# Performance work log

Measured on AMD Instinct MI355X. Metric: run time of the kernel, lower is better.

Reference implementation:

```python
"""Hybrid diffusion / flow-matching backbone: 4 layers of parallel head groups
(bidirectional RG-LRU | windowed GQA with sinks | bidirectional Mamba-2 SSD)
over a context prefix plus latent tokens, adaLN-modulated.

Inputs:  x (BATCH, SEQ, D_MODEL) latent tokens, c (BATCH, D_MODEL) conditioning,
         ctx (BATCH, CTX_LEN, D_MODEL) context tokens, c_ctx (D_MODEL,) context modulation,
         plus per-layer parameters stacked on a leading DEPTH axis.
Output:  (BATCH, SEQ, D_MODEL) latent stream after DEPTH layers.
"""
import jax, jax.numpy as jnp
from jax import lax
import numpy as np

D_MODEL = 2048
BATCH = 8
SEQ = 2048
DEPTH = 4

GRID_W = 64
CTX_LEN = 256
EPS = 1e-6

CONV_W = 4
CONV_LEFT = 2

LRU_WIDTH = D_MODEL // 2
LRU_BLOCKS = 16
LRU_BLOCK = LRU_WIDTH // LRU_BLOCKS
LRU_C = 8.0

HEAD_DIM = 128
ATT_HEADS = D_MODEL // 256
ATT_KV_HEADS = 2
ATT_GROUP = ATT_HEADS // ATT_KV_HEADS
ATT_WIDTH = ATT_HEADS * HEAD_DIM
KV_WIDTH = ATT_KV_HEADS * HEAD_DIM
WINDOW = 128
ATT_BLOCK = 128
ROPE_THETA = 10000.0

SSD_WIDTH = D_MODEL // 2
SSD_HEAD_DIM = 64
SSD_HEADS = SSD_WIDTH // SSD_HEAD_DIM
SSD_GROUPS = 2
SSD_HPG = SSD_HEADS // SSD_GROUPS
SSD_STATE = 128
SSD_CHUNK = 128
SSD_BC = SSD_GROUPS * SSD_STATE
SSD_CONV_CH = SSD_WIDTH + 2 * SSD_BC

MIX_WIDTH = LRU_WIDTH + ATT_WIDTH + SSD_WIDTH
IN_SIZES = (LRU_WIDTH, LRU_WIDTH, ATT_WIDTH, KV_WIDTH, KV_WIDTH, ATT_WIDTH, SSD_CONV_CH, SSD_WIDTH, SSD_HEADS)
IN_WIDTH = sum(IN_SIZES)


def rmsnorm(x, w):
    xf = x.astype(jnp.float32)
    y = xf * lax.rsqrt(jnp.mean(xf * xf, axis=-1, keepdims=True) + EPS)
    return (y * w.astype(jnp.float32)).astype(x.dtype)


def modulation(cond, ada_w, ada_b):
    m = jax.nn.silu(cond) @ ada_w + ada_b
    return jnp.split(m, 3, axis=-1)


def split_cols(p):
    idx, acc = [], 0
    for s in IN_SIZES[:-1]:
        acc += s
        idx.append(acc)
    return jnp.split(p, idx, axis=-1)


def dwconv_centred(x, w, b):
    ch = x.shape[-1]
    y = lax.conv_general_dilated(x, w[:, None, :], window_strides=(1,),
                                 padding=[(CONV_LEFT, CONV_W - 1 - CONV_LEFT)],
                                 dimension_numbers=('NWC', 'WIO', 'NWC'),
                                 feature_group_count=ch)
    return y + b


def maybe_flip(t, rev):
    return jnp.flip(t, axis=1) if rev else t


def rope_2d(n_lat):
    rows = n_lat // GRID_W
    row = jnp.repeat(jnp.arange(rows), GRID_W).astype(jnp.float32)
    col = jnp.tile(jnp.arange(GRID_W), rows).astype(jnp.float32)
    n_freq = HEAD_DIM // 4
    inv = ROPE_THETA ** (-jnp.arange(n_freq, dtype=jnp.float32) / n_freq)
    ang = jnp.concatenate([row[:, None] * inv, col[:, None] * inv], axis=-1)
    return jnp.cos(ang), jnp.sin(ang)


def apply_rope(x, cos, sin):
    x1, x2 = jnp.split(x, 2, axis=-1)
    c = cos[None, :, None, :].astype(x.dtype)
    s = sin[None, :, None, :].astype(x.dtype)
    return jnp.concatenate([x1 * c - x2 * s, x1 * s + x2 * c], axis=-1)


def linear_scan(a, b, reverse):
    def combine(l, r):
        al, bl = l
        ar, br = r
        return al * ar, ar * bl + br
    _, h = lax.associative_scan(combine, (a, b), axis=1, reverse=reverse)
    return h


def rglru_scan(xc, w_a, b_a, w_x, b_x, lam, h0, reverse):
    bsz, L, W = xc.shape
    xf = xc.astype(jnp.float32)
    xb = xf.reshape(bsz, L, LRU_BLOCKS, LRU_BLOCK)
    r = jax.nn.sigmoid(jnp.einsum('blhi,hij->blhj', xb, w_a.astype(jnp.float32)).reshape(bsz, L, W) + b_a)
    i = jax.nn.sigmoid(jnp.einsum('blhi,hij->blhj', xb, w_x.astype(jnp.float32)).reshape(bsz, L, W) + b_x)
    log_a = -LRU_C * r * jax.nn.softplus(-lam.astype(jnp.float32))
    a = jnp.exp(log_a)
    b = jnp.sqrt(-jnp.expm1(2.0 * log_a)) * (i * xf)
    first = L - 1 if reverse else 0
    b = b.at[:, first].add(a[:, first] * h0)
    h = linear_scan(a, b, reverse)
    h_last = h[:, 0] if reverse else h[:, -1]
    return h, h_last


def rglru_mixer(xc, xl, conv_w, conv_b, ga_w, ga_b, gx_w, gx_b, lam):
    xc = dwconv_centred(xc, conv_w, conv_b)
    xl = dwconv_centred(xl, conv_w, conv_b)
    bsz = xl.shape[0]
    outs_c, outs_l = [], []
    for d, rev in enumerate((False, True)):
        h0 = jnp.zeros((bsz, LRU_WIDTH), jnp.float32)
        h_c, hc_last = rglru_scan(xc, ga_w[d], ga_b[d], gx_w[d], gx_b[d], lam[d], h0, rev)
        h_l, _ = rglru_scan(xl, ga_w[d], ga_b[d], gx_w[d], gx_b[d], lam[d], hc_last, rev)
        outs_c.append(h_c)
        outs_l.append(h_l)
    return (outs_c[0] + outs_c[1]).astype(xc.dtype), (outs_l[0] + outs_l[1]).astype(xl.dtype)


def window_attention(qc, kc, vc, ql, kl, vl, sink):
    bsz, S = ql.shape[:2]
    C = kc.shape[1]
    nb = S // ATT_BLOCK
    scale = HEAD_DIM ** -0.5
    sink_f = sink.astype(jnp.float32).reshape(ATT_KV_HEADS, ATT_GROUP)
    qb = ql.reshape(bsz, nb, ATT_BLOCK, ATT_KV_HEADS, ATT_GROUP, HEAD_DIM)
    pad = ((0, 0), (ATT_BLOCK, ATT_BLOCK), (0, 0), (0, 0))
    kp = jnp.pad(kl, pad).reshape(bsz, nb + 2, ATT_BLOCK, ATT_KV_HEADS, HEAD_DIM)
    vp = jnp.pad(vl, pad).reshape(bsz, nb + 2, ATT_BLOCK, ATT_KV_HEADS, HEAD_DIM)
    kb = jnp.concatenate([kp[:, :-2], kp[:, 1:-1], kp[:, 2:]], axis=2)
    vb = jnp.concatenate([vp[:, :-2], vp[:, 1:-1], vp[:, 2:]], axis=2)
    s_lat = jnp.einsum('bnqkgd,bnjkd->bnkgqj', qb, kb).astype(jnp.float32) * scale
    s_ctx = jnp.einsum('bnqkgd,bckd->bnkgqc', qb, kc).astype(jnp.float32) * scale
    qpos = jnp.arange(nb)[:, None] * ATT_BLOCK + jnp.arange(ATT_BLOCK)[None]
    kpos = jnp.arange(nb)[:, None] * ATT_BLOCK - ATT_BLOCK + jnp.arange(3 * ATT_BLOCK)[None]
    rel = qpos[:, :, None] - kpos[:, None, :]
    valid = (jnp.abs(rel) <= WINDOW) & (kpos[:, None, :] >= 0) & (kpos[:, None, :] < S)
    s_lat = jnp.where(valid[None, :, None, None], s_lat, -jnp.inf)
    sink_l = jnp.broadcast_to(sink_f[None, None, :, :, None, None], s_lat.shape[:-1] + (1,))
    p = jax.nn.softmax(jnp.concatenate([s_lat, s_ctx, sink_l], axis=-1), axis=-1)
    nk = 3 * ATT_BLOCK
    p_lat = p[..., :nk].astype(vl.dtype)
    p_ctx = p[..., nk:nk + C].astype(vl.dtype)
    o_l = jnp.einsum('bnkgqj,bnjkd->bnqkgd', p_lat, vb) + jnp.einsum('bnkgqc,bckd->bnqkgd', p_ctx, vc)
    o_l = o_l.reshape(bsz, S, ATT_WIDTH)
    qcg = qc.reshape(bsz, C, ATT_KV_HEADS, ATT_GROUP, HEAD_DIM)
    s_cc = jnp.einsum('bqkgd,bckd->bkgqc', qcg, kc).astype(jnp.float32) * scale
    sink_c = jnp.broadcast_to(sink_f[None, :, :, None, None], s_cc.shape[:-1] + (1,))
    pc = jax.nn.softmax(jnp.concatenate([s_cc, sink_c], axis=-1), axis=-1)[..., :C].astype(vc.dtype)
    o_c = jnp.einsum('bkgqc,bckd->bqkgd', pc, vc).reshape(bsz, C, ATT_WIDTH)
    return o_c, o_l


def ssd_chunked(x, dt, A, Bm, Cm, h0):
    bsz, L = x.shape[:2]
    Q = SSD_CHUNK
    nc = L // Q
    G, R = SSD_GROUPS, SSD_HPG
    x = x.astype(jnp.float32).reshape(bsz, nc, Q, G, R, SSD_HEAD_DIM)
    dt = dt.reshape(bsz, nc, Q, G, R)
    Bm = Bm.astype(jnp.float32).reshape(bsz, nc, Q, G, SSD_STATE)
    Cm = Cm.astype(jnp.float32).reshape(bsz, nc, Q, G, SSD_STATE)
    Acs = jnp.cumsum(dt * A.reshape(G, R), axis=2)
    A_last = Acs[:, :, -1]
    seg = Acs[:, :, :, None] - Acs[:, :, None, :]
    tril = jnp.tril(jnp.ones((Q, Q), bool))[:, :, None, None]
    decay = jnp.exp(jnp.where(tril, seg, -jnp.inf))
    CB = jnp.einsum('bcign,bcjgn->bcijg', Cm, Bm)
    Wm = CB[..., None] * decay * dt[:, :, None]
    y_diag = jnp.einsum('bcijgr,bcjgrp->bcigrp', Wm, x)
    w_state = jnp.exp(A_last[:, :, None] - Acs) * dt
    states = jnp.einsum('bcjgn,bcjgrp->bcgrpn', Bm, x * w_state[..., None])
    def step(h, inp):
        dec, st = inp
        return jnp.exp(dec)[..., None, None] * h + st, h
    h_final, h_in = lax.scan(step, h0, (jnp.moveaxis(A_last, 1, 0), jnp.moveaxis(states, 1, 0)))
    h_in = jnp.moveaxis(h_in, 0, 1)
    y_off = jnp.einsum('bcign,bcgrpn->bcigrp', Cm, h_in) * jnp.exp(Acs)[..., None]
    y = (y_diag + y_off).reshape(bsz, L, SSD_HEADS, SSD_HEAD_DIM)
    return y, h_final


def ssd_prep(xbc, conv_w, conv_b):
    xbc = jax.nn.silu(dwconv_centred(xbc, conv_w, conv_b))
    xs, Bm, Cm = jnp.split(xbc, [SSD_WIDTH, SSD_WIDTH + SSD_BC], axis=-1)
    bsz, L = xs.shape[:2]
    return (xs.reshape(bsz, L, SSD_HEADS, SSD_HEAD_DIM),
            Bm.reshape(bsz, L, SSD_GROUPS, SSD_STATE),
            Cm.reshape(bsz, L, SSD_GROUPS, SSD_STATE))


def ssd_mixer(xbc_c, z_c, dt_c, xbc_l, z_l, dt_l, conv_w, conv_b, dt_bias, A_log, D_skip, norm_w):
    xc, Bc, Cc = ssd_prep(xbc_c, conv_w, conv_b)
    xl, Bl, Cl = ssd_prep(xbc_l, conv_w, conv_b)
    bsz = xl.shape[0]
    Df = D_skip.astype(jnp.float32)[:, None]
    y_c = Df * xc.astype(jnp.float32)
    y_l = Df * xl.astype(jnp.float32)
    for d, rev in enumerate((False, True)):
        A = -jnp.exp(A_log[d].astype(jnp.float32))
        dtc = jax.nn.softplus(dt_c.astype(jnp.float32) + dt_bias[d])
        dtl = jax.nn.softplus(dt_l.astype(jnp.float32) + dt_bias[d])
        h0 = jnp.zeros((bsz, SSD_GROUPS, SSD_HPG, SSD_HEAD_DIM, SSD_STATE), jnp.float32)
        yc_d, hc = ssd_chunked(maybe_flip(xc, rev), maybe_flip(dtc, rev), A,
                               maybe_flip(Bc, rev), maybe_flip(Cc, rev), h0)
        yl_d, _ = ssd_chunked(maybe_flip(xl, rev), maybe_flip(dtl, rev), A,
                              maybe_flip(Bl, rev), maybe_flip(Cl, rev), hc)
        y_c = y_c + maybe_flip(yc_d, rev)
        y_l = y_l + maybe_flip(yl_d, rev)
    y_c = y_c.reshape(bsz, -1, SSD_WIDTH).astype(xbc_c.dtype)
    y_l = y_l.reshape(bsz, -1, SSD_WIDTH).astype(xbc_l.dtype)
    return rmsnorm(y_c * jax.nn.silu(z_c), norm_w), rmsnorm(y_l * jax.nn.silu(z_l), norm_w)


def hybrid_layer(ctx_h, x, c, c_ctx, cos, sin, update_ctx,
                 norm_w, ada_w, ada_b, w_in,
                 lru_conv_w, lru_conv_b, lru_ga_w, lru_ga_b, lru_gx_w, lru_gx_b, lru_lambda,
                 att_q_norm, att_k_norm, att_sink,
                 ssd_conv_w, ssd_conv_b, ssd_dt_bias, ssd_A_log, ssd_D, ssd_norm_w, w_out):
    bsz, S = x.shape[:2]
    C = ctx_h.shape[1]
    shift_l, scale_l, gate_l = modulation(c, ada_w, ada_b)
    shift_c, scale_c, gate_c = modulation(c_ctx, ada_w, ada_b)
    u_l = rmsnorm(x, norm_w) * (1.0 + scale_l[:, None]) + shift_l[:, None]
    u_c = rmsnorm(ctx_h, norm_w) * (1.0 + scale_c) + shift_c
    lx_c, lg_c, q_c, k_c, v_c, ag_c, xbc_c, z_c, dt_c = split_cols(u_c @ w_in)
    lx_l, lg_l, q_l, k_l, v_l, ag_l, xbc_l, z_l, dt_l = split_cols(u_l @ w_in)
    lru_c, lru_l = rglru_mixer(lx_c, lx_l, lru_conv_w, lru_conv_b, lru_ga_w, lru_ga_b,
                               lru_gx_w, lru_gx_b, lru_lambda)
    qc = rmsnorm(q_c.reshape(bsz, C, ATT_HEADS, HEAD_DIM), att_q_norm)
    kc = rmsnorm(k_c.reshape(bsz, C, ATT_KV_HEADS, HEAD_DIM), att_k_norm)
    vc = v_c.reshape(bsz, C, ATT_KV_HEADS, HEAD_DIM)
    ql = apply_rope(rmsnorm(q_l.reshape(bsz, S, ATT_HEADS, HEAD_DIM), att_q_norm), cos, sin)
    kl = apply_rope(rmsnorm(k_l.reshape(bsz, S, ATT_KV_HEADS, HEAD_DIM), att_k_norm), cos, sin)
    vl = v_l.reshape(bsz, S, ATT_KV_HEADS, HEAD_DIM)
    att_c, att_l = window_attention(qc, kc, vc, ql, kl, vl, att_sink)
    ssd_c, ssd_l = ssd_mixer(xbc_c, z_c, dt_c, xbc_l, z_l, dt_l, ssd_conv_w, ssd_conv_b,
                             ssd_dt_bias, ssd_A_log, ssd_D, ssd_norm_w)
    mix_l = jnp.concatenate([lru_l * jax.nn.silu(lg_l), att_l * jax.nn.silu(ag_l), ssd_l], axis=-1)
    x_new = x + gate_l[:, None] * (mix_l @ w_out)
    if update_ctx:
        mix_c = jnp.concatenate([lru_c * jax.nn.silu(lg_c), att_c * jax.nn.silu(ag_c), ssd_c], axis=-1)
        ctx_h = ctx_h + gate_c * (mix_c @ w_out)
    return ctx_h, x_new


def setup_inputs(seed: int = 0) -> dict:
    key = jax.random.key(seed)
    ks = jax.random.split(key, 28)
    f32 = jnp.float32
    nrm = lambda k, shape, s: jax.random.normal(k, shape, f32) * s
    a0 = jax.random.uniform(ks[14], (DEPTH, 2, LRU_WIDTH), f32, 0.9, 0.999)
    s_gate = a0 ** (1.0 / LRU_C)
    lru_lambda = jnp.log(s_gate) - jnp.log1p(-s_gate)
    dt0 = jnp.exp(jax.random.uniform(ks[19], (DEPTH, 2, SSD_HEADS), f32, np.log(1e-3), np.log(1e-1)))
    ssd_dt_bias = dt0 + jnp.log(-jnp.expm1(-dt0))
    ssd_A_log = jnp.log(jax.random.uniform(ks[20], (DEPTH, 2, SSD_HEADS), f32, 1.0, 16.0))
    return {
        'x': nrm(ks[0], (BATCH, SEQ, D_MODEL), 1.0),
        'c': nrm(ks[1], (BATCH, D_MODEL), 1.0),
        'ctx': nrm(ks[2], (BATCH, CTX_LEN, D_MODEL), 1.0),
        'c_ctx': nrm(ks[3], (D_MODEL,), 1.0),
        'norm_w': 1.0 + nrm(ks[4], (DEPTH, D_MODEL), 0.02),
        'ada_w': nrm(ks[5], (DEPTH, D_MODEL, 3 * D_MODEL), 0.5 * D_MODEL ** -0.5),
        'ada_b': nrm(ks[6], (DEPTH, 3 * D_MODEL), 0.01),
        'w_in': nrm(ks[7], (DEPTH, D_MODEL, IN_WIDTH), D_MODEL ** -0.5),
        'lru_conv_w': nrm(ks[8], (DEPTH, CONV_W, LRU_WIDTH), CONV_W ** -0.5),
        'lru_conv_b': nrm(ks[9], (DEPTH, LRU_WIDTH), 0.01),
        'lru_ga_w': nrm(ks[10], (DEPTH, 2, LRU_BLOCKS, LRU_BLOCK, LRU_BLOCK), LRU_BLOCK ** -0.5),
        'lru_ga_b': nrm(ks[11], (DEPTH, 2, LRU_WIDTH), 0.01),
        'lru_gx_w': nrm(ks[12], (DEPTH, 2, LRU_BLOCKS, LRU_BLOCK, LRU_BLOCK), LRU_BLOCK ** -0.5),
        'lru_gx_b': nrm(ks[13], (DEPTH, 2, LRU_WIDTH), 0.01),
        'lru_lambda': lru_lambda,
        'att_q_norm': 1.0 + nrm(ks[15], (DEPTH, HEAD_DIM), 0.02),
        'att_k_norm': 1.0 + nrm(ks[16], (DEPTH, HEAD_DIM), 0.02),
        'att_sink': nrm(ks[17], (DEPTH, ATT_HEADS), 0.5),
        'ssd_conv_w': nrm(ks[18], (DEPTH, CONV_W, SSD_CONV_CH), CONV_W ** -0.5),
        'ssd_conv_b': nrm(ks[21], (DEPTH, SSD_CONV_CH), 0.01),
        'ssd_dt_bias': ssd_dt_bias,
        'ssd_A_log': ssd_A_log,
        'ssd_D': 1.0 + nrm(ks[22], (DEPTH, SSD_HEADS), 0.1),
        'ssd_norm_w': 1.0 + nrm(ks[23], (DEPTH, SSD_WIDTH), 0.02),
        'w_out': nrm(ks[24], (DEPTH, MIX_WIDTH, D_MODEL), MIX_WIDTH ** -0.5),
    }


def reference(x, c, ctx, c_ctx, norm_w, ada_w, ada_b, w_in,
              lru_conv_w, lru_conv_b, lru_ga_w, lru_ga_b, lru_gx_w, lru_gx_b, lru_lambda,
              att_q_norm, att_k_norm, att_sink,
              ssd_conv_w, ssd_conv_b, ssd_dt_bias, ssd_A_log, ssd_D, ssd_norm_w, w_out):
    cos, sin = rope_2d(x.shape[1])
    ctx_h = ctx
    for l in range(DEPTH):
        ctx_h, x = hybrid_layer(
            ctx_h, x, c, c_ctx, cos, sin, l < DEPTH - 1,
            norm_w[l], ada_w[l], ada_b[l], w_in[l],
            lru_conv_w[l], lru_conv_b[l], lru_ga_w[l], lru_ga_b[l], lru_gx_w[l], lru_gx_b[l], lru_lambda[l],
            att_q_norm[l], att_k_norm[l], att_sink[l],
            ssd_conv_w[l], ssd_conv_b[l], ssd_dt_bias[l], ssd_A_log[l], ssd_D[l], ssd_norm_w[l], w_out[l])
    return x
```

## Files before the change

### kernel.hip

```cpp
#include <hip/hip_runtime.h>
#include <hip/hip_cooperative_groups.h>
#include <cstdio>
#include <cstdint>
namespace cg = cooperative_groups;
#define DUP_X1A 0
#define DUP_X1B 0
#define DUP_ATT 0
#define DUP_X3A 0
#define DUP_X3B 0
#define DUP_G1 0
#define DUP_P0 0
#define DUP_NORM 0
#define DUP_SYNC 0
#define DUP_E1 0
#define DUP_SWEEP 0
#define DUP_STATES 0
#define DUP_FINAL 0
#define DUP_X1Q 0
#define DUP_ATTQ 0
#define DUP_X3Q 0

__device__ __forceinline__ int tidx() { int t = (int)threadIdx.x; asm volatile("" : "+v"(t)); return t; }

namespace pg8 {
#define PG8_LAS __attribute__((address_space(3)))
typedef unsigned short bf16_t;
typedef short bf16x8 __attribute__((ext_vector_type(8)));
typedef float f32x4 __attribute__((ext_vector_type(4)));
typedef unsigned u32x4 __attribute__((ext_vector_type(4)));
constexpr int BM = 256, BK = 64, HALF = 128, HTB = HALF * BK * 2  , STAGE_BYTES = 8 * HTB, NXCD = 8, WGM = 8;

__host__ __device__ __forceinline__ int lds_byte(int r, int c) { const int st = (r >> 4) * 2 + (c >> 5), rr = r & 15, cc = c & 31, ob = rr * 64 + cc * 2; return st * 1024 + (ob ^ (((ob >> 9) & 1) << 5)); }
__host__ __device__ __forceinline__ void stage_rc(int b, int& R, int& C) { const int st = b / 1024, sb = b % 1024, swz = sb ^ (((sb >> 9) & 1) << 5); R = (st >> 1) * 16 + swz / 64; C = (st & 1) * 32 + (swz % 64) / 2; }
__host__ __device__ __forceinline__ int perm32(int rho) { const int n = rho >> 4, i = rho & 15; return 8 * (i >> 2) + 4 * n + (i & 3); }

struct Unit { int pm, pn; };
struct Gemm { const bf16_t* A; const bf16_t* Bt; int M, N, K; };

struct Order {
    int nM, nN, nwg, G, c, skipctx;
    __device__ void init(int nM_, int nN_, int G_, int c_, int skip_) { nM = nM_; nN = nN_; nwg = nM * nN; G = G_; c = c_; skipctx = skip_; }
    __device__ bool next(int i, Unit& u) const {
        const long L = (long)i * G + c; if (L >= nwg) return false;
        int wgid = (int)L; { const int q = nwg / NXCD, r = nwg % NXCD, xcd = wgid % NXCD, off = wgid / NXCD; wgid = (xcd < r ? xcd * (q + 1) : r * (q + 1) + (xcd - r) * q) + off; }
        const int nig = WGM * nN, gid = wgid / nig, fm = gid * WGM, gsz = (nM - fm) < WGM ? (nM - fm) : WGM;
        int pm = fm + ((wgid % nig) % gsz); u.pn = (wgid % nig) / gsz;
        if (skipctx) pm = (pm >> 3) * 9 + 1 + (pm & 7);
        u.pm = pm; return true;
    }
    __device__ __forceinline__ void a_ready(const Unit&) const {}
    __device__ __forceinline__ void done(const Unit&) const {}
};
typedef __bf16 bf16x2_t __attribute__((ext_vector_type(2)));
typedef float f32x2_t __attribute__((ext_vector_type(2)));
__device__ __forceinline__ unsigned cvt_pk_bf16(float lo, float hi) { f32x2_t v = {lo, hi}; bf16x2_t b = __builtin_convertvector(v, bf16x2_t); return __builtin_bit_cast(unsigned, b); }

template <class Epi, class Sched>
__device__ __forceinline__ void gemm_phase(PG8_LAS unsigned char* lds, const Gemm g, const Sched& S, const Epi& E) {
    const int tid = tidx(), wid = __builtin_amdgcn_readfirstlane(tid >> 6), lane = tid & 63, wr = wid >> 2, wc = wid & 3, fr = lane & 15, fq = lane >> 4;
    const int K = g.K, nt = K / BK;
    unsigned voffA[2], voffB[2];
#pragma unroll
    for (int i = 0; i < 2; ++i) { int R, C; stage_rc(tid * 16 + i * 8192, R, C); const int Rb = Epi::PERM ? ((R & ~31) + perm32(R & 31)) : R;
        voffA[i] = (unsigned)(R * K + C) * 2u; voffB[i] = (unsigned)(Rb * K + C) * 2u; }
    const size_t kstep = (size_t)(BK * 2);
    const size_t hstep = (size_t)HALF * K * 2;
    const size_t tstep = 2 * hstep;
    const unsigned ldsw = (unsigned)wid * 1024u;
    const int aoff = lds_byte(wr * 64 + fr, fq * 8), boff = lds_byte(wc * 32 + fr, fq * 8);
#define PG8_SA(b, h) (((b) * 2 + (h)) * HTB)
#define PG8_SB(b, h) ((4 + (b) * 2 + (h)) * HTB)
#define PG8_STAGE(bufoff, gbase, voff) do { _Pragma("unroll") for (int _i = 0; _i < 2; ++_i) \
        __builtin_amdgcn_global_load_lds((const unsigned*)((const char*)(gbase) + (voff)[_i]), (PG8_LAS unsigned*)(lds + (bufoff) + ldsw + _i * 8192), 16, 0, 0); } while (0)
#define PG8_LDA(dst, b, h) do { _Pragma("unroll") for (int m = 0; m < 4; ++m) _Pragma("unroll") for (int k = 0; k < 2; ++k) dst[m][k] = *(const PG8_LAS bf16x8*)(lds + PG8_SA(b, h) + aoff + m * 2048 + k * 1024); } while (0)
#define PG8_LDB(dst, b, h) do { _Pragma("unroll") for (int n = 0; n < 2; ++n) _Pragma("unroll") for (int k = 0; k < 2; ++k) dst[n][k] = *(const PG8_LAS bf16x8*)(lds + PG8_SB(b, h) + boff + n * 2048 + k * 1024); } while (0)
#define PG8_MMA(ai, bj, At, Bt) do { __builtin_amdgcn_s_setprio(1); _Pragma("unroll") for (int m = 0; m < 4; ++m) _Pragma("unroll") for (int n = 0; n < 2; ++n) _Pragma("unroll") for (int k = 0; k < 2; ++k) \
        acc[ai][bj][m][n] = __builtin_amdgcn_mfma_f32_16x16x32_bf16(Bt[n][k], At[m][k], acc[ai][bj][m][n], 0, 0, 0); __builtin_amdgcn_s_setprio(0); } while (0)
#define PG8_WAIT_V(n) asm volatile("s_waitcnt vmcnt(" #n ")" ::: "memory")
#define PG8_WAIT_L(n) asm volatile("s_waitcnt lgkmcnt(" #n ")" ::: "memory")
#define PG8_BAR __builtin_amdgcn_s_barrier()
#define PG8_SCHED __builtin_amdgcn_sched_barrier(0)
    Unit cur, nxt; int ui = 0;
    if (!S.next(0, cur)) return;
    f32x4 acc[2][2][4][2];
#pragma unroll
    for (int a = 0; a < 2; ++a)
#pragma unroll
        for (int b = 0; b < 2; ++b)
#pragma unroll
            for (int m = 0; m < 4; ++m)
#pragma unroll
                for (int n = 0; n < 2; ++n) acc[a][b][m][n] = (f32x4){0.f, 0.f, 0.f, 0.f};
    bf16x8 At[4][2], B0[2][2], B1[2][2];
    const char* cA = (const char*)g.A + (size_t)cur.pm * tstep; const char* cB = (const char*)g.Bt + (size_t)cur.pn * tstep;
    S.a_ready(cur);
    PG8_STAGE(PG8_SB(0, 0), cB, voffB); PG8_STAGE(PG8_SA(0, 0), cA, voffA); PG8_STAGE(PG8_SB(0, 1), cB + hstep, voffB); PG8_STAGE(PG8_SA(0, 1), cA + hstep, voffA);
    if (wr == 1) PG8_BAR;
    PG8_WAIT_V(4); PG8_BAR;
    PG8_STAGE(PG8_SB(1, 0), cB + kstep, voffB); PG8_STAGE(PG8_SA(1, 0), cA + kstep, voffA); PG8_STAGE(PG8_SB(1, 1), cB + hstep + kstep, voffB);
    PG8_WAIT_V(6); PG8_BAR;
    for (;;) {
        const bool has_next = S.next(ui + 1, nxt);
        const char* nA = has_next ? (const char*)g.A + (size_t)nxt.pm * tstep : cA; const char* nB = has_next ? (const char*)g.Bt + (size_t)nxt.pn * tstep : cB;
        for (int t = 0; t < nt; t += 2) {
            const bool last = (t == nt - 2);
            const char* a1 = cA + (size_t)(t + 1) * kstep;
            const char* a2 = last ? nA : cA + (size_t)(t + 2) * kstep; const char* b2 = last ? nB : cB + (size_t)(t + 2) * kstep;
            const char* a3 = a2 + kstep; const char* b3 = b2 + kstep;
            if (last && has_next) S.a_ready(nxt);
            PG8_LDB(B0, 0, 0); PG8_SCHED; PG8_LDA(At, 0, 0); PG8_STAGE(PG8_SA(1, 1), a1 + hstep, voffA);
            PG8_WAIT_L(8); PG8_BAR; PG8_WAIT_L(0); PG8_MMA(0, 0, At, B0); PG8_BAR; PG8_SCHED;
            PG8_LDB(B1, 0, 1); PG8_STAGE(PG8_SB(0, 0), b2, voffB);
            PG8_BAR; PG8_WAIT_L(0); PG8_MMA(0, 1, At, B1); PG8_BAR;
            PG8_LDA(At, 0, 1); PG8_STAGE(PG8_SA(0, 0), a2, voffA);
            PG8_BAR; PG8_WAIT_L(0); PG8_MMA(1, 0, At, B0); PG8_BAR; PG8_SCHED;
            PG8_STAGE(PG8_SB(0, 1), b2 + hstep, voffB);
            PG8_WAIT_V(6); PG8_BAR; PG8_MMA(1, 1, At, B1); PG8_BAR;
            PG8_LDB(B0, 1, 0); PG8_SCHED; PG8_LDA(At, 1, 0); PG8_STAGE(PG8_SA(0, 1), a2 + hstep, voffA);
            PG8_WAIT_L(8); PG8_BAR; PG8_WAIT_L(0); PG8_MMA(0, 0, At, B0); PG8_BAR; PG8_SCHED;
            PG8_LDB(B1, 1, 1); PG8_STAGE(PG8_SB(1, 0), b3, voffB);
            PG8_BAR; PG8_WAIT_L(0); PG8_MMA(0, 1, At, B1); PG8_BAR;
            PG8_LDA(At, 1, 1); PG8_STAGE(PG8_SA(1, 0), a3, voffA);
            PG8_BAR; PG8_WAIT_L(0); PG8_MMA(1, 0, At, B0); PG8_BAR; PG8_SCHED;
            PG8_STAGE(PG8_SB(1, 1), b3 + hstep, voffB);
            PG8_WAIT_V(6); PG8_BAR; PG8_MMA(1, 1, At, B1); PG8_BAR;
        }
        if constexpr (!Epi::AFTER_DRAIN) { E(acc, cur, wr, wc, fr, fq); S.done(cur); }
        if (!has_next) break;
#pragma unroll
        for (int a = 0; a < 2; ++a)
#pragma unroll
            for (int b = 0; b < 2; ++b)
#pragma unroll
                for (int m = 0; m < 4; ++m)
#pragma unroll
                    for (int n = 0; n < 2; ++n) acc[a][b][m][n] = (f32x4){0.f, 0.f, 0.f, 0.f};
        cur = nxt; cA = nA; cB = nB; ++ui;
    }
    PG8_WAIT_V(0);
    if (wr == 0) PG8_BAR;
    PG8_BAR;
    if constexpr (Epi::AFTER_DRAIN) { E.fused(acc, cur, wr, wc, fr, fq, lds, wid, lane); S.done(cur); }
#undef PG8_SA
#undef PG8_SB
#undef PG8_STAGE
#undef PG8_LDA
#undef PG8_LDB
#undef PG8_MMA
#undef PG8_WAIT_V
#undef PG8_WAIT_L
#undef PG8_BAR
#undef PG8_SCHED
}
}

using pg8::bf16_t; using pg8::bf16x8; using pg8::f32x4; using pg8::cvt_pk_bf16;
typedef float f32x16 __attribute__((ext_vector_type(16)));
typedef float f32x8 __attribute__((ext_vector_type(8)));
typedef unsigned u32x2 __attribute__((ext_vector_type(2)));
typedef unsigned u32x4 __attribute__((ext_vector_type(4)));

constexpr int DM = 2048, TPB = 2304, NTOK = 18432, LDP = 7424, MIXW = 3072, NCH = 18;
constexpr int C_LX = 0, C_LG = 1024, C_Q = 2048, C_K = 3072, C_V = 3328, C_AG = 3584, C_XBC = 4608, C_Z = 6144, C_DT = 7168;
constexpr size_t SZ_WTIN = (size_t)4 * 7424 * 2048 * 2, SZ_WTOUT = (size_t)4 * 2048 * 3072 * 2, SZ_MOD = (size_t)4 * 9 * 6144 * 4, SZ_U = (size_t)NTOK * 2048 * 2,
                 SZ_P = (size_t)NTOK * LDP * 2, SZ_MIX = (size_t)NTOK * MIXW * 2, SZ_XB = (size_t)NTOK * 2048 * 4, SZ_ST = (size_t)8 * 2 * 18 * 16 * 8192 * 2,
                 SZ_AL = (size_t)8 * 2 * 18 * 16 * 4, SZ_SUM = (size_t)8 * 2 * 18 * 1024 * 4;
constexpr size_t OFF_WTIN = 0, OFF_WTOUT = OFF_WTIN + SZ_WTIN, OFF_MOD = OFF_WTOUT + SZ_WTOUT, OFF_U = OFF_MOD + SZ_MOD, OFF_P = OFF_U + SZ_U, OFF_MIX = OFF_P + SZ_P,
                 OFF_XB = OFF_MIX + SZ_MIX, OFF_ST = OFF_XB + SZ_XB, OFF_AL = OFF_ST + SZ_ST, OFF_SUMA = OFF_AL + SZ_AL, OFF_SUMB = OFF_SUMA + SZ_SUM, OFF_BAR = OFF_SUMB + SZ_SUM, OFF_SBC = OFF_BAR + 32768, OFF_SBT = OFF_SBC + (size_t)NTOK * 512 * 2, OFF_DTA = OFF_SBT + (size_t)8 * 18 * 2 * 16384 * 2,
                 OFF_ACS = OFF_DTA + (size_t)NTOK * 32 * 4, OFF_HINL = OFF_ACS + (size_t)NTOK * 32 * 4, OFF_GW = OFF_HINL + SZ_SUM, OFF_DTP = OFF_GW + (size_t)4 * 16 * 16384 * 2, WS_END = OFF_DTP + (size_t)NTOK * 16 * 4;
constexpr size_t OFF_LXC = OFF_U, OFF_SXT = OFF_U + (size_t)NTOK * 1024 * 2;
constexpr int LDS_BYTES = 131072 + 16;

struct Params {
    const float *x, *c, *ctx, *c_ctx, *norm_w, *ada_w, *ada_b, *w_in, *lru_conv_w, *lru_conv_b, *lru_ga_w, *lru_ga_b, *lru_gx_w, *lru_gx_b, *lru_lambda,
        *att_q_norm, *att_k_norm, *att_sink, *ssd_conv_w, *ssd_conv_b, *ssd_dt_bias, *ssd_A_log, *ssd_D, *ssd_norm_w, *w_out;
    float* out;
    unsigned char* ws;
};
#define WS_WTIN(p) ((bf16_t*)((p).ws + OFF_WTIN))
#define WS_WTOUT(p) ((bf16_t*)((p).ws + OFF_WTOUT))
#define WS_MOD(p) ((float*)((p).ws + OFF_MOD))
#define WS_U(p) ((bf16_t*)((p).ws + OFF_U))
#define WS_P(p) ((bf16_t*)((p).ws + OFF_P))
#define WS_MIX(p) ((bf16_t*)((p).ws + OFF_MIX))
#define WS_XB(p) ((float*)((p).ws + OFF_XB))
#define WS_ST(p) ((bf16_t*)((p).ws + OFF_ST))
#define WS_AL(p) ((float*)((p).ws + OFF_AL))
#define WS_SUMA(p) ((float*)((p).ws + OFF_SUMA))
#define WS_SUMB(p) ((float*)((p).ws + OFF_SUMB))
#define WS_LXC(p) ((bf16_t*)((p).ws + OFF_LXC))
#define WS_SXT(p) ((bf16_t*)((p).ws + OFF_SXT))
#define WS_SBC(p) ((bf16_t*)((p).ws + OFF_SBC))
#define WS_SBT(p) ((bf16_t*)((p).ws + OFF_SBT))
#define WS_DTA(p) ((float*)((p).ws + OFF_DTA))
#define WS_ACS(p) ((float*)((p).ws + OFF_ACS))
#define WS_HINL(p) ((float*)((p).ws + OFF_HINL))
#define WS_GW(p) ((bf16_t*)((p).ws + OFF_GW))
#define WS_DTP(p) ((float*)((p).ws + OFF_DTP))

__device__ __forceinline__ float bf2f(bf16_t v) { return __uint_as_float(((unsigned)v) << 16); }
__device__ __forceinline__ bf16_t f2bf(float f) { return (bf16_t)(cvt_pk_bf16(f, 0.f) & 0xffffu); }
__device__ __forceinline__ float siluf(float v) { return v * __builtin_amdgcn_rcpf(1.f + __expf(-v)); }
__device__ __forceinline__ float sigmf(float v) { return __builtin_amdgcn_rcpf(1.f + __expf(-v)); }
__device__ __forceinline__ float softplusf(float v) { return v > 20.f ? v : log1pf(__expf(v)); }
__device__ __forceinline__ float wave_sum(float v) {
#pragma unroll
    for (int o = 1; o < 64; o <<= 1) v += __shfl_xor(v, o);
    return v;
}
__device__ __forceinline__ f32x8 unpack8(const u32x4 w) {
    f32x8 f;
    f[0] = __uint_as_float(w.x << 16); f[1] = __uint_as_float(w.x & 0xffff0000u); f[2] = __uint_as_float(w.y << 16); f[3] = __uint_as_float(w.y & 0xffff0000u);
    f[4] = __uint_as_float(w.z << 16); f[5] = __uint_as_float(w.z & 0xffff0000u); f[6] = __uint_as_float(w.w << 16); f[7] = __uint_as_float(w.w & 0xffff0000u);
    return f;
}
__device__ __forceinline__ u32x4 pack8(const f32x8 f) { u32x4 w; w.x = cvt_pk_bf16(f[0], f[1]); w.y = cvt_pk_bf16(f[2], f[3]); w.z = cvt_pk_bf16(f[4], f[5]); w.w = cvt_pk_bf16(f[6], f[7]); return w; }
__device__ __forceinline__ int chunk_at(int d, int pos) { return d == 0 ? pos : (pos < 2 ? 1 - pos : 19 - pos); }
__device__ __forceinline__ int pos_of(int d, int c) { return d == 0 ? c : (c < 2 ? 1 - c : 19 - c); }
__device__ __forceinline__ int rowmap32(int reg, int lane) { return (reg & 3) + 8 * (reg >> 2) + 4 * (lane >> 5); }

template <int K> __device__ __forceinline__ void mm32(f32x16& acc, const bf16_t* A, int lda, const bf16_t* B, int ldb, int lane) {
    const bf16_t* pa = A + (lane & 31) * lda + 8 * (lane >> 5);
    const bf16_t* pb = B + (lane & 31) * ldb + 8 * (lane >> 5);
#pragma unroll
    for (int k = 0; k < K; k += 16) {
        const bf16x8 a = *(const bf16x8*)(pa + k);
        const bf16x8 b = *(const bf16x8*)(pb + k);
        acc = __builtin_amdgcn_mfma_f32_32x32x16_bf16(a, b, acc, 0, 0, 0);
    }
}

template <int NC, bool SILU, bool TRANS>
__device__ __forceinline__ void stage_conv_tile(bf16_t* dst, int ld, const bf16_t* Pb, int t0, int col0, const float* cw, int CS, const float* cb, int tid) {
    constexpr int CG = NC / 8;
    const int lo = t0 < 256 ? 0 : 256, hi = t0 < 256 ? 256 : TPB;
    for (int idx = tid; idx < 128 * CG; idx += 512) {
        int cgi, tl;
        if (TRANS) { tl = idx & 127; cgi = idx >> 7; } else { cgi = idx % CG; tl = idx / CG; }
        const int t = t0 + tl;
        const f32x4 b0 = *(const f32x4*)(cb + cgi * 8), b1 = *(const f32x4*)(cb + cgi * 8 + 4);
        f32x8 acc; acc[0] = b0.x; acc[1] = b0.y; acc[2] = b0.z; acc[3] = b0.w; acc[4] = b1.x; acc[5] = b1.y; acc[6] = b1.z; acc[7] = b1.w;
#pragma unroll
        for (int k = 0; k < 4; ++k) {
            const int tt = t - 2 + k;
            if (tt >= lo && tt < hi) {
                const f32x8 v = unpack8(*(const u32x4*)(Pb + (size_t)tt * LDP + col0 + cgi * 8));
                const f32x4 w0 = *(const f32x4*)(cw + k * CS + cgi * 8), w1 = *(const f32x4*)(cw + k * CS + cgi * 8 + 4);
                acc[0] += w0.x * v[0]; acc[1] += w0.y * v[1]; acc[2] += w0.z * v[2]; acc[3] += w0.w * v[3];
                acc[4] += w1.x * v[4]; acc[5] += w1.y * v[5]; acc[6] += w1.z * v[6]; acc[7] += w1.w * v[7];
            }
        }
        if (SILU) {
#pragma unroll
            for (int e = 0; e < 8; ++e) acc[e] = siluf(acc[e]);
        }
        if (TRANS) {
#pragma unroll
            for (int e = 0; e < 8; ++e) dst[(cgi * 8 + e) * ld + tl] = f2bf(acc[e]);
        } else {
            *(u32x4*)(dst + tl * ld + cgi * 8) = pack8(acc);
        }
    }
}

__device__ __forceinline__ void transpose_item(const float* W, int K, int N, int nblk, bf16_t* WT, float* scr, int item, int lane) {
    const int kb = item / nblk, nb = item % nblk, k0 = 64 * kb, n0 = 32 * nb;
    const int n = n0 + (lane & 31);
#pragma unroll 8
    for (int i = 0; i < 32; ++i) { const int kk = 2 * i + (lane >> 5); scr[kk * 33 + (lane & 31)] = (n < N) ? W[(size_t)(k0 + kk) * N + n] : 0.f; }
    asm volatile("s_waitcnt lgkmcnt(0)" ::: "memory");
    const int c = lane & 7;
#pragma unroll
    for (int j = 0; j < 4; ++j) {
        const int nn = (lane >> 3) + 8 * j; const float* s = scr + (8 * c) * 33 + nn;
        u32x4 o; o.x = cvt_pk_bf16(s[0 * 33], s[1 * 33]); o.y = cvt_pk_bf16(s[2 * 33], s[3 * 33]); o.z = cvt_pk_bf16(s[4 * 33], s[5 * 33]); o.w = cvt_pk_bf16(s[6 * 33], s[7 * 33]);
        *(u32x4*)(WT + (size_t)(n0 + nn) * K + k0 + 8 * c) = o;
    }
    asm volatile("s_waitcnt lgkmcnt(0)" ::: "memory");
}

__device__ __forceinline__ void phase0(const Params& p, unsigned char* shm, int G) {
    const int tid = tidx(), lane = tid & 63, wave = tid >> 6;
    float* sf = (float*)shm;
    float* MOD = WS_MOD(p);
    for (int item = blockIdx.x; item < 96; item += G) {
        const int l = item / 24, cgp = item % 24;
        __syncthreads();
        for (int idx = tid; idx < 9 * 2048; idx += 512) { const int r = idx >> 11, k = idx & 2047; const float v = r < 8 ? p.c[r * 2048 + k] : p.c_ctx[k]; sf[idx] = siluf(v); }
        __syncthreads();
        f32x4 acc[9];
#pragma unroll
        for (int r = 0; r < 9; ++r) acc[r] = (f32x4){0.f, 0.f, 0.f, 0.f};
        const float* wp = p.ada_w + ((size_t)l * 2048 + wave * 256) * 6144 + cgp * 256 + lane * 4;
#pragma unroll 4
        for (int kk = 0; kk < 256; ++kk) {
            const f32x4 wv = *(const f32x4*)(wp + (size_t)kk * 6144);
            const int k = wave * 256 + kk;
#pragma unroll
            for (int r = 0; r < 9; ++r) { const float s = sf[r * 2048 + k]; acc[r] += wv * s; }
        }
        __syncthreads();
#pragma unroll
        for (int r = 0; r < 9; ++r) *(f32x4*)(sf + (wave * 9 + r) * 256 + lane * 4) = acc[r];
        __syncthreads();
        for (int idx = tid; idx < 9 * 256; idx += 512) {
            const int r = idx >> 8, col = idx & 255; float s = p.ada_b[l * 6144 + cgp * 256 + col];
#pragma unroll
            for (int w = 0; w < 8; ++w) s += sf[(w * 9 + r) * 256 + col];
            MOD[(size_t)(l * 9 + r) * 6144 + cgp * 256 + col] = s;
        }
    }
    __syncthreads();
    float* scr = sf + wave * (64 * 33);
    const int gw = blockIdx.x * 8 + wave, NGW = G * 8;
    constexpr int I_IN = 32 * 232, I_OUT = 48 * 64;
    for (int it = gw; it < 4 * (I_IN + I_OUT); it += NGW) {
        if (it < 4 * I_IN) { const int l = it / I_IN, r = it % I_IN; transpose_item(p.w_in + (size_t)l * 2048 * 7184, 2048, 7184, 232, WS_WTIN(p) + (size_t)l * 7424 * 2048, scr, r, lane); }
        else { const int it2 = it - 4 * I_IN, l = it2 / I_OUT, r = it2 % I_OUT; transpose_item(p.w_out + (size_t)l * 3072 * 2048, 3072, 2048, 64, WS_WTOUT(p) + (size_t)l * 2048 * 3072, scr, r, lane); }
    }
    for (int idx = (int)blockIdx.x * 512 + tid; idx < 4 * 16 * 16384; idx += G * 512) {
        const int i = idx & 63, o = (idx >> 6) & 63, gate = (idx >> 12) & 1, d = (idx >> 13) & 1, j = (idx >> 14) & 15, l = idx >> 18;
        const float* w = gate ? p.lru_gx_w : p.lru_ga_w;
        WS_GW(p)[idx] = f2bf(w[(size_t)((l * 2 + d) * 16 + j) * 4096 + i * 64 + o]);
    }
}

__device__ __forceinline__ const float* xrow_src(const Params& p, int l, int row) {
    const int b = row / TPB, t = row % TPB;
    if (l == 0) return t < 256 ? p.ctx + ((size_t)b * 256 + t) * DM : p.x + ((size_t)b * 2048 + (t - 256)) * DM;
    return WS_XB(p) + (size_t)row * DM;
}
__device__ __forceinline__ void norm_phase(const Params& p, int l, int G) {
    const int lane = tidx() & 63, wave = tidx() >> 6;
    bf16_t* U = WS_U(p);
    for (int row = blockIdx.x * 8 + wave; row < NTOK; row += G * 8) {
        const int b = row / TPB, t = row % TPB;
        const float* src = xrow_src(p, l, row);
        const float* md = WS_MOD(p) + (size_t)(l * 9 + (t < 256 ? 8 : b)) * 6144;
        f32x4 v[8]; float ss = 0.f;
#pragma unroll
        for (int j = 0; j < 8; ++j) { v[j] = *(const f32x4*)(src + 4 * lane + 256 * j); ss += v[j].x * v[j].x + v[j].y * v[j].y + v[j].z * v[j].z + v[j].w * v[j].w; }
        ss = wave_sum(ss);
        const float rstd = rsqrtf(ss * (1.f / 2048.f) + 1e-6f);
#pragma unroll
        for (int j = 0; j < 8; ++j) {
            const int col = 4 * lane + 256 * j;
            const f32x4 nw = *(const f32x4*)(p.norm_w + l * 2048 + col), sh = *(const f32x4*)(md + col), sc = *(const f32x4*)(md + 2048 + col);
            const f32x4 y = v[j] * rstd * nw * (sc + 1.f) + sh;
            u32x2 w; w.x = cvt_pk_bf16(y.x, y.y); w.y = cvt_pk_bf16(y.z, y.w);
            *(u32x2*)(U + (size_t)row * DM + col) = w;
        }
    }
}

struct EpiG1 {
    static constexpr bool PERM = false, AFTER_DRAIN = false;
    bf16_t* P;
    __device__ __forceinline__ void operator()(const f32x4 (&acc)[2][2][4][2], const pg8::Unit& u, int wr, int wc, int fr, int fq) const {
        const int row0 = u.pm * 256 + wr * 64 + fr, col0 = u.pn * 256 + wc * 32 + 4 * fq;
#pragma unroll
        for (int ai = 0; ai < 2; ++ai)
#pragma unroll
            for (int m = 0; m < 4; ++m) { bf16_t* rowp = P + (size_t)(row0 + ai * 128 + m * 16) * LDP + col0;
#pragma unroll
                for (int bj = 0; bj < 2; ++bj)
#pragma unroll
                    for (int n = 0; n < 2; ++n) { const f32x4 v = acc[ai][bj][m][n]; u32x2 w; w.x = cvt_pk_bf16(v.x, v.y); w.y = cvt_pk_bf16(v.z, v.w); *(u32x2*)(rowp + bj * 128 + n * 16) = w; } }
    }
};
struct EpiG2 {
    static constexpr bool PERM = false, AFTER_DRAIN = false;
    Params p; int l;
    __device__ __forceinline__ void operator()(const f32x4 (&acc)[2][2][4][2], const pg8::Unit& u, int wr, int wc, int fr, int fq) const {
        const int row0 = u.pm * 256 + wr * 64 + fr, col0 = u.pn * 256 + wc * 32 + 4 * fq;
#pragma unroll
        for (int ai = 0; ai < 2; ++ai)
#pragma unroll
            for (int m = 0; m < 4; ++m) {
                const int row = row0 + ai * 128 + m * 16, b = row / TPB, t = row % TPB;
                if (l == 3 && t < 256) continue;
                const float* xo = xrow_src(p, l, row);
                float* dst = (l == 3) ? p.out + ((size_t)b * 2048 + (t - 256)) * DM : WS_XB(p) + (size_t)row * DM;
                const float* gt = WS_MOD(p) + (size_t)(l * 9 + (t < 256 ? 8 : b)) * 6144 + 4096;
#pragma unroll
                for (int bj = 0; bj < 2; ++bj)
#pragma unroll
                    for (int n = 0; n < 2; ++n) { const int col = col0 + bj * 128 + n * 16; const f32x4 xv = *(const f32x4*)(xo + col), g = *(const f32x4*)(gt + col); *(f32x4*)(dst + col) = xv + g * acc[ai][bj][m][n]; }
            }
    }
};

__device__ __forceinline__ void qkprep_row(const Params& p, int l, int row, int lane) {
    const int t = row % TPB;
    bf16_t* rp = WS_P(p) + (size_t)row * LDP;
    float cs = 1.f, sn = 0.f;
    if (t >= 256) {
        const int s = t - 256, rr = s >> 6, cc = s & 63, f = lane & 31;
        const float inv = exp2f(-(float)f * (13.287712379549449f / 32.f));
        const float ang = (float)(lane < 32 ? rr : cc) * inv;
        cs = __cosf(ang); sn = __sinf(ang);
    }
#pragma unroll
    for (int slot = 0; slot < 10; ++slot) {
        const int col = slot < 8 ? C_Q + slot * 128 : C_K + (slot - 8) * 128;
        const float* w = slot < 8 ? p.att_q_norm + l * 128 : p.att_k_norm + l * 128;
        const float v1 = bf2f(rp[col + lane]), v2 = bf2f(rp[col + 64 + lane]);
        const float ss = wave_sum(v1 * v1 + v2 * v2);
        const float rstd = rsqrtf(ss * (1.f / 128.f) + 1e-6f);
        const float y1 = v1 * rstd * w[lane], y2 = v2 * rstd * w[64 + lane];
        float o1 = y1 * cs - y2 * sn, o2 = y1 * sn + y2 * cs;
        if (slot < 8) { o1 *= 0.08838834764831845f; o2 *= 0.08838834764831845f; }
        rp[col + lane] = f2bf(o1); rp[col + 64 + lane] = f2bf(o2);
    }
}

template <int D>
__device__ __forceinline__ void lru_sweep_item(const Params& p, int l, int item, unsigned char* shm) {
    const int tid = tidx(), lane = tid & 63, wave = tid >> 6, ch = tid & 63, seg = tid >> 6;
    const int j = item & 15, b = item >> 4;
    bf16_t* sX = (bf16_t*)shm; bf16_t* sW = (bf16_t*)(shm + 18432);
    float* sA = (float*)(shm + 36864); float* sB = (float*)(shm + 69632); float* sSA = (float*)(shm + 102400); float* sSB = (float*)(shm + 104448);
    bf16_t* sOut = (bf16_t*)(shm + 106496);
    const int mi = wave & 3, nj = wave >> 2, cl = nj * 32 + (lane & 31), cgl = j * 64 + cl;
    const float ba = p.lru_ga_b[(l * 2 + D) * 1024 + cgl], bx = p.lru_gx_b[(l * 2 + D) * 1024 + cgl], sp = softplusf(-p.lru_lambda[(l * 2 + D) * 1024 + cgl]);
    __syncthreads();
    {
        u32x4 wr2[2];
#pragma unroll
        for (int k = 0; k < 2; ++k) { const int idx = tid + k * 512; wr2[k] = *(const u32x4*)(WS_GW(p) + (size_t)(l * 16 + j) * 16384 + D * 8192 + idx * 8); }
#pragma unroll
        for (int k = 0; k < 2; ++k) { const int idx = tid + k * 512; *(u32x4*)(sW + (idx >> 3) * 72 + (idx & 7) * 8) = wr2[k]; }
    }
    u32x4 xr[2], lgr[2], hfr[2];
    {
        const size_t tok0 = (size_t)b * TPB + chunk_at(D, 0) * 128;
#pragma unroll
        for (int k = 0; k < 2; ++k) {
            const int idx = tid + k * 512;
            xr[k] = *(const u32x4*)(WS_LXC(p) + (tok0 + (idx >> 3)) * 1024 + j * 64 + (idx & 7) * 8);
            if (D == 1) { lgr[k] = *(const u32x4*)(WS_P(p) + (tok0 + (idx >> 3)) * LDP + C_LG + j * 64 + (idx & 7) * 8); hfr[k] = *(const u32x4*)(WS_MIX(p) + (tok0 + (idx >> 3)) * MIXW + j * 64 + (idx & 7) * 8); }
        }
    }
    float carry = 0.f;
#pragma unroll 1
    for (int pos = 0; pos < NCH; ++pos) {
        const size_t tok0 = (size_t)b * TPB + chunk_at(D, pos) * 128;
#pragma unroll
        for (int k = 0; k < 2; ++k) { const int idx = tid + k * 512; *(u32x4*)(sX + (idx >> 3) * 72 + (idx & 7) * 8) = xr[k]; }
        u32x4 lgc[2], hfc[2];
        if (D == 1) { lgc[0] = lgr[0]; lgc[1] = lgr[1]; hfc[0] = hfr[0]; hfc[1] = hfr[1]; }
        if (pos + 1 < NCH) {
            const size_t tokn = (size_t)b * TPB + chunk_at(D, pos + 1) * 128;
#pragma unroll
            for (int k = 0; k < 2; ++k) {
                const int idx = tid + k * 512;
                xr[k] = *(const u32x4*)(WS_LXC(p) + (tokn + (idx >> 3)) * 1024 + j * 64 + (idx & 7) * 8);
                if (D == 1) { lgr[k] = *(const u32x4*)(WS_P(p) + (tokn + (idx >> 3)) * LDP + C_LG + j * 64 + (idx & 7) * 8); hfr[k] = *(const u32x4*)(WS_MIX(p) + (tokn + (idx >> 3)) * MIXW + j * 64 + (idx & 7) * 8); }
            }
        }
        __syncthreads();
        {
            f32x16 ga, gx;
#pragma unroll
            for (int r = 0; r < 16; ++r) { ga[r] = 0.f; gx[r] = 0.f; }
            mm32<64>(ga, sX + mi * 32 * 72, 72, sW + (nj * 32) * 72, 72, lane);
            mm32<64>(gx, sX + mi * 32 * 72, 72, sW + (64 + nj * 32) * 72, 72, lane);
#pragma unroll
            for (int r = 0; r < 16; ++r) {
                const int tl = mi * 32 + rowmap32(r, lane);
                const float rg = sigmf(ga[r] + ba), ig = sigmf(gx[r] + bx);
                const float a = __expf(-8.f * rg * sp), mult = __builtin_amdgcn_sqrtf(fmaxf(1.f - a * a, 0.f));
                const float xv = bf2f(sX[tl * 72 + cl]);
                sA[tl * 64 + cl] = a; sB[tl * 64 + cl] = mult * ig * xv;
            }
        }
        __syncthreads();
        {
            float A = 1.f, Bc = 0.f;
#pragma unroll
            for (int q = 0; q < 16; ++q) { const int tl = seg * 16 + (D == 0 ? q : 15 - q); const float a = sA[tl * 64 + ch], bb = sB[tl * 64 + ch]; A = a * A; Bc = a * Bc + bb; }
            sSA[seg * 64 + ch] = A; sSB[seg * 64 + ch] = Bc;
        }
        __syncthreads();
        {
            float h = carry, cn = carry;
            const int myord = D == 0 ? seg : 7 - seg;
#pragma unroll
            for (int s = 0; s < 8; ++s) { const int sg = D == 0 ? s : 7 - s; const float a = sSA[sg * 64 + ch], bb = sSB[sg * 64 + ch]; cn = a * cn + bb; if (s < myord) h = cn; }
            carry = cn;
#pragma unroll
            for (int q = 0; q < 16; ++q) { const int tl = seg * 16 + (D == 0 ? q : 15 - q); h = sA[tl * 64 + ch] * h + sB[tl * 64 + ch]; sOut[tl * 72 + ch] = f2bf(h); }
        }
        __syncthreads();
#pragma unroll
        for (int k = 0; k < 2; ++k) {
            const int idx = tid + k * 512, rr = idx >> 3, ck = idx & 7;
            const u32x4 hv = *(const u32x4*)(sOut + rr * 72 + ck * 8);
            bf16_t* dst = WS_MIX(p) + (tok0 + rr) * MIXW + j * 64 + ck * 8;
            if (D == 0) *(u32x4*)dst = hv;
            else {
                const f32x8 a = unpack8(hv), f = unpack8(hfc[k]), g = unpack8(lgc[k]);
                f32x8 o;
#pragma unroll
                for (int e = 0; e < 8; ++e) o[e] = (a[e] + f[e]) * siluf(g[e]);
                *(u32x4*)dst = pack8(o);
            }
        }
    }
}

__device__ __forceinline__ void prep_elem(const Params& p, int l, int G) {
    const int gt = (int)blockIdx.x * 512 + tidx(), NT = G * 512;
    for (int idx = gt; idx < NTOK * 192; idx += NT) {
        const int tok = idx / 192, cgi = idx % 192, b = tok / TPB, t = tok % TPB;
        const int lo = t < 256 ? 0 : 256, hi = t < 256 ? 256 : TPB;
        int col, CS; const float *cw, *cb; bf16_t* dst; bool act;
        if (cgi < 128) { col = C_LX + cgi * 8; cw = p.lru_conv_w + l * 4096 + cgi * 8; CS = 1024; cb = p.lru_conv_b + l * 1024 + cgi * 8; act = false; dst = WS_LXC(p) + (size_t)tok * 1024 + cgi * 8; }
        else { const int c2 = (cgi - 128) * 8; col = C_XBC + 1024 + c2; cw = p.ssd_conv_w + l * 6144 + 1024 + c2; CS = 1536; cb = p.ssd_conv_b + l * 1536 + 1024 + c2; act = true; dst = WS_SBC(p) + (size_t)tok * 512 + c2; }
        const bf16_t* src = WS_P(p) + (size_t)b * TPB * LDP + col;
        u32x4 raw[4];
#pragma unroll
        for (int k = 0; k < 4; ++k) { const int tt = t - 2 + k; raw[k] = (tt >= lo && tt < hi) ? *(const u32x4*)(src + (size_t)tt * LDP) : (u32x4){0u, 0u, 0u, 0u}; }
        const f32x4 b0 = *(const f32x4*)cb, b1 = *(const f32x4*)(cb + 4);
        f32x8 acc; acc[0] = b0.x; acc[1] = b0.y; acc[2] = b0.z; acc[3] = b0.w; acc[4] = b1.x; acc[5] = b1.y; acc[6] = b1.z; acc[7] = b1.w;
#pragma unroll
        for (int k = 0; k < 4; ++k) {
            const f32x8 v = unpack8(raw[k]);
            const f32x4 w0 = *(const f32x4*)(cw + k * CS), w1 = *(const f32x4*)(cw + k * CS + 4);
            acc[0] += w0.x * v[0]; acc[1] += w0.y * v[1]; acc[2] += w0.z * v[2]; acc[3] += w0.w * v[3];
            acc[4] += w1.x * v[4]; acc[5] += w1.y * v[5]; acc[6] += w1.z * v[6]; acc[7] += w1.w * v[7];
        }
        if (act) {
#pragma unroll
            for (int e = 0; e < 8; ++e) acc[e] = siluf(acc[e]);
        }
        *(u32x4*)dst = pack8(acc);
    }
}
__device__ __forceinline__ void prep_tile_item(const Params& p, int l, int item, unsigned char* shm) {
    const int tid = tidx();
    const int t20 = item % 20, bc = item / 20, c = bc % NCH, b = bc / NCH, t0 = c * 128;
    const bf16_t* Pb = WS_P(p) + (size_t)b * TPB * LDP;
    bf16_t* sT = (bf16_t*)shm;
    int ch0; bf16_t* dst;
    if (t20 < 16) { ch0 = t20 * 64; dst = WS_SXT(p) + ((size_t)((b * 18 + c) * 16 + t20)) * 8192; }
    else { const int q = t20 - 16, g = q >> 1, nh = q & 1; ch0 = 1024 + g * 128 + nh * 64; dst = WS_SBT(p) + ((size_t)((b * 18 + c) * 2 + g)) * 16384 + (size_t)nh * 64 * 128; }
    __syncthreads();
    stage_conv_tile<64, true, true>(sT, 136, Pb, t0, C_XBC + ch0, p.ssd_conv_w + l * 6144 + ch0, 1536, p.ssd_conv_b + l * 1536 + ch0, tid);
    __syncthreads();
#pragma unroll
    for (int k = 0; k < 2; ++k) { const int idx = tid + k * 512, r = idx >> 4, ck = idx & 15; *(u32x4*)(dst + r * 128 + ck * 8) = *(const u32x4*)(sT + r * 136 + ck * 8); }
}
__device__ __forceinline__ void prep_dt_item(const Params& p, int l, int item) {
    const int tid = tidx();
    const int c = item % NCH, b = item / NCH;
    const int col32 = tid >> 4, h = col32 >> 1, d = col32 & 1, lane16 = tid & 15, seg = d == 0 ? lane16 : 15 - lane16;
    const float A = -__expf(p.ssd_A_log[(l * 2 + d) * 16 + h]), bias = p.ssd_dt_bias[(l * 2 + d) * 16 + h];
    const float* src = WS_DTP(p) + ((size_t)b * TPB + c * 128) * 16 + h;
    float dtv[8], cs[8], run = 0.f;
    float rawv[8];
#pragma unroll
    for (int q = 0; q < 8; ++q) { const int j = seg * 8 + (d == 0 ? q : 7 - q); rawv[q] = src[j * 16]; }
#pragma unroll
    for (int q = 0; q < 8; ++q) { dtv[q] = softplusf(rawv[q] + bias); run += dtv[q] * A; cs[q] = run; }
    float incl = run;
#pragma unroll
    for (int off = 1; off < 16; off <<= 1) { const float v = __shfl_up(incl, off, 16); if (lane16 >= off) incl += v; }
    const float excl = incl - run;
    float* dta = WS_DTA(p) + ((size_t)(b * 18 + c) * 128) * 32 + col32;
    float* acs = WS_ACS(p) + ((size_t)(b * 18 + c) * 128) * 32 + col32;
#pragma unroll
    for (int q = 0; q < 8; ++q) { const int j = seg * 8 + (d == 0 ? q : 7 - q); dta[j * 32] = dtv[q]; acs[j * 32] = cs[q] + excl; }
    if (lane16 == 15) WS_AL(p)[((b * 2 + d) * 18 + c) * 16 + h] = incl;
}
__device__ __forceinline__ void ssd_states_item(const Params& p, int l, int item, unsigned char* shm) {
    const int tid = tidx(), lane = tid & 63, wave = tid >> 6;
    const int g = item & 1, bc = item >> 1, c = bc % NCH, b = bc / NCH;
    bf16_t* sBT = (bf16_t*)shm; bf16_t* sXw = (bf16_t*)(shm + 34816);
    float* sDt = (float*)(shm + 69632); float* sAcs = (float*)(shm + 77824); bf16_t* sO = (bf16_t*)(shm + 86016); float* sWg = (float*)(shm + 120832);
    const bf16_t* xt = WS_SXT(p) + ((size_t)((b * 18 + c) * 16 + g * 8)) * 8192;
    const bf16_t* btp = WS_SBT(p) + ((size_t)((b * 18 + c) * 2 + g)) * 16384;
    __syncthreads();
    {
        const size_t o = ((size_t)(b * 18 + c) * 128 + (tid >> 2)) * 32 + g * 16 + (tid & 3) * 4;
        const f32x4 vdt = *(const f32x4*)(WS_DTA(p) + o), vac = *(const f32x4*)(WS_ACS(p) + o);
        u32x4 bt[4];
#pragma unroll
        for (int k = 0; k < 4; ++k) { const int idx = tid + k * 512; bt[k] = *(const u32x4*)(btp + (idx >> 4) * 128 + (idx & 15) * 8); }
        *(f32x4*)(sDt + (tid >> 2) * 16 + (tid & 3) * 4) = vdt; *(f32x4*)(sAcs + (tid >> 2) * 16 + (tid & 3) * 4) = vac;
#pragma unroll
        for (int k = 0; k < 4; ++k) { const int idx = tid + k * 512; *(u32x4*)(sBT + (idx >> 4) * 136 + (idx & 15) * 8) = bt[k]; }
    }
    u32x4 xr[2];
#pragma unroll
    for (int k = 0; k < 2; ++k) { const int idx = tid + k * 512; xr[k] = *(const u32x4*)(xt + (idx >> 4) * 128 + (idx & 15) * 8); }
    __syncthreads();
#pragma unroll
    for (int k = 0; k < 4; ++k) { const int idx = tid + k * 512, jj = idx >> 4, col = idx & 15; const float al = (col & 1) == 0 ? sAcs[127 * 16 + col] : sAcs[col]; sWg[col * 128 + jj] = __expf(al - sAcs[jj * 16 + col]) * sDt[jj * 16 + col]; }
#pragma unroll 1
    for (int hh = 0; hh < 8; ++hh) {
        const int h = g * 8 + hh;
        u32x4 xn[2] = {xr[0], xr[1]};
        if (hh < 7) {
#pragma unroll
            for (int k = 0; k < 2; ++k) { const int idx = tid + k * 512; xn[k] = *(const u32x4*)(xt + (size_t)(hh + 1) * 8192 + (idx >> 4) * 128 + (idx & 15) * 8); }
        }
        __syncthreads();
#pragma unroll
        for (int k = 0; k < 2; ++k) {
            const int idx = tid + k * 512, pp = idx >> 4, j8 = (idx & 15) * 8;
            const f32x8 xv = unpack8(xr[k]);
#pragma unroll
            for (int d = 0; d < 2; ++d) {
                const f32x4 w0 = *(const f32x4*)(sWg + (hh * 2 + d) * 128 + j8), w1 = *(const f32x4*)(sWg + (hh * 2 + d) * 128 + j8 + 4);
                f32x8 o;
                o[0] = xv[0] * w0.x; o[1] = xv[1] * w0.y; o[2] = xv[2] * w0.z; o[3] = xv[3] * w0.w; o[4] = xv[4] * w1.x; o[5] = xv[5] * w1.y; o[6] = xv[6] * w1.z; o[7] = xv[7] * w1.w;
                *(u32x4*)(sXw + d * 8704 + pp * 136 + j8) = pack8(o);
            }
        }
        __syncthreads();
        const int mi = wave & 1, nj = wave >> 1;
#pragma unroll
        for (int d = 0; d < 2; ++d) {
            f32x16 acc;
#pragma unroll
            for (int r = 0; r < 16; ++r) acc[r] = 0.f;
            mm32<128>(acc, sXw + d * 8704 + mi * 32 * 136, 136, sBT + nj * 32 * 136, 136, lane);
#pragma unroll
            for (int r = 0; r < 16; ++r) sO[d * 8704 + (mi * 32 + rowmap32(r, lane)) * 136 + nj * 32 + (lane & 31)] = f2bf(acc[r]);
        }
        __syncthreads();
#pragma unroll
        for (int d = 0; d < 2; ++d) {
            bf16_t* base = WS_ST(p) + ((size_t)((b * 2 + d) * 18 + c) * 16 + h) * 8192;
#pragma unroll
            for (int k = 0; k < 2; ++k) { const int idx = tid + k * 512; *(u32x4*)(base + idx * 8) = *(const u32x4*)(sO + d * 8704 + (idx >> 4) * 136 + (idx & 15) * 8); }
        }
        xr[0] = xn[0]; xr[1] = xn[1];
    }
}
__device__ __forceinline__ void ssd_recur_item(const Params& p, int item) {
    const int tid = tidx();
    const int d = item & 1, h = (item >> 1) & 15, b = item >> 5;
    f32x8 h0, h1;
#pragma unroll
    for (int e = 0; e < 8; ++e) { h0[e] = 0.f; h1[e] = 0.f; }
    for (int pos = 0; pos < NCH; ++pos) {
        const int c = chunk_at(d, pos);
        bf16_t* ptr = WS_ST(p) + ((size_t)((b * 2 + d) * 18 + c) * 16 + h) * 8192 + tid * 16;
        const f32x8 s0 = unpack8(*(const u32x4*)ptr), s1 = unpack8(*(const u32x4*)(ptr + 8));
        const float e = __expf(WS_AL(p)[((b * 2 + d) * 18 + c) * 16 + h]);
        *(u32x4*)ptr = pack8(h0); *(u32x4*)(ptr + 8) = pack8(h1);
        h0 = h0 * e + s0; h1 = h1 * e + s1;
    }
}
__device__ __forceinline__ void ssd_final_item(const Params& p, int l, int item, unsigned char* shm) {
    const int tid = tidx(), lane = tid & 63, wave = tid >> 6;
    const int g = item & 1, bc = item >> 1, c = bc % NCH, b = bc / NCH, t0 = c * 128;
    const size_t tok0 = (size_t)b * TPB + t0;
    bf16_t* sC = (bf16_t*)shm; bf16_t* sBW = (bf16_t*)(shm + 34816); bf16_t* sXT = (bf16_t*)(shm + 69632); bf16_t* sH = (bf16_t*)(shm + 87040);
    float* sDt = (float*)(shm + 104448); float* sAcs = (float*)(shm + 112640);
    bf16_t* sY = sBW;
    const bf16_t* xt = WS_SXT(p) + ((size_t)((b * 18 + c) * 16 + g * 8)) * 8192;
    const bf16_t* zt = WS_P(p) + tok0 * LDP + C_Z + g * 512;
    const bf16_t* hin0 = WS_ST(p) + ((size_t)((b * 2 + 0) * 18 + c) * 16 + g * 8) * 8192;
    const bf16_t* hin1 = WS_ST(p) + ((size_t)((b * 2 + 1) * 18 + c) * 16 + g * 8) * 8192;
    __syncthreads();
    u32x4 xr[2], zr[2], h0r[2];
    {
        const size_t o = ((size_t)(b * 18 + c) * 128 + (tid >> 2)) * 32 + g * 16 + (tid & 3) * 4;
        const f32x4 vdt = *(const f32x4*)(WS_DTA(p) + o), vac = *(const f32x4*)(WS_ACS(p) + o);
        u32x4 cr[4], br[4];
#pragma unroll
        for (int k = 0; k < 4; ++k) { const int idx = tid + k * 512; const bf16_t* s = WS_SBC(p) + (tok0 + (idx >> 4)) * 512 + g * 128 + (idx & 15) * 8; br[k] = *(const u32x4*)s; cr[k] = *(const u32x4*)(s + 256); }
#pragma unroll
        for (int k = 0; k < 2; ++k) {
            const int idx = tid + k * 512;
            xr[k] = *(const u32x4*)(xt + (idx >> 4) * 128 + (idx & 15) * 8);
            zr[k] = *(const u32x4*)(zt + (size_t)(idx >> 3) * LDP + (idx & 7) * 8);
            h0r[k] = *(const u32x4*)(hin0 + idx * 8);
        }
        *(f32x4*)(sDt + (tid >> 2) * 16 + (tid & 3) * 4) = vdt; *(f32x4*)(sAcs + (tid >> 2) * 16 + (tid & 3) * 4) = vac;
#pragma unroll
        for (int k = 0; k < 4; ++k) { const int idx = tid + k * 512; *(u32x4*)(sC + (idx >> 4) * 136 + (idx & 15) * 8) = cr[k]; *(u32x4*)(sBW + (idx >> 4) * 136 + (idx & 15) * 8) = br[k]; }
    }
    __syncthreads();
    const int cmi = wave >> 1, cnj0 = (wave & 1) * 2;
    f32x16 cb0, cb1;
#pragma unroll
    for (int r = 0; r < 16; ++r) { cb0[r] = 0.f; cb1[r] = 0.f; }
    mm32<128>(cb0, sC + cmi * 32 * 136, 136, sBW + cnj0 * 32 * 136, 136, lane);
    mm32<128>(cb1, sC + cmi * 32 * 136, 136, sBW + (cnj0 + 1) * 32 * 136, 136, lane);
    const int ymi = wave & 3, ynj = wave >> 2;
#pragma unroll 1
    for (int hh = 0; hh < 8; ++hh) {
        const int h = g * 8 + hh;
        __syncthreads();
#pragma unroll
        for (int k = 0; k < 2; ++k) { const int idx = tid + k * 512; *(u32x4*)(sXT + (idx >> 4) * 136 + (idx & 15) * 8) = xr[k]; *(u32x4*)(sH + (idx >> 4) * 136 + (idx & 15) * 8) = h0r[k]; }
        u32x4 h1r[2];
#pragma unroll
        for (int k = 0; k < 2; ++k) h1r[k] = *(const u32x4*)(hin1 + (size_t)hh * 8192 + (tid + k * 512) * 8);
        f32x16 yacc;
#pragma unroll
        for (int r = 0; r < 16; ++r) yacc[r] = 0.f;
#pragma unroll 1
        for (int d = 0; d < 2; ++d) {
            const int col = hh * 2 + d;
            if (d == 1) {
                __syncthreads();
#pragma unroll
                for (int k = 0; k < 2; ++k) { const int idx = tid + k * 512; *(u32x4*)(sH + (idx >> 4) * 136 + (idx & 15) * 8) = h1r[k]; }
            }
#pragma unroll
            for (int tt = 0; tt < 2; ++tt) {
                const int jg = (cnj0 + tt) * 32 + (lane & 31);
                const float acj = sAcs[jg * 16 + col], dtj = sDt[jg * 16 + col];
#pragma unroll
                for (int r = 0; r < 16; ++r) {
                    const int ig = cmi * 32 + rowmap32(r, lane);
                    const bool valid = d == 0 ? (jg <= ig) : (jg >= ig);
                    const float cbv = tt == 0 ? cb0[r] : cb1[r];
                    const float val = valid ? cbv * __expf(sAcs[ig * 16 + col] - acj) * dtj : 0.f;
                    sBW[ig * 136 + jg] = f2bf(val);
                }
            }
            __syncthreads();
            f32x16 ad, ao;
#pragma unroll
            for (int r = 0; r < 16; ++r) { ad[r] = 0.f; ao[r] = 0.f; }
            mm32<128>(ad, sBW + ymi * 32 * 136, 136, sXT + ynj * 32 * 136, 136, lane);
            mm32<128>(ao, sC + ymi * 32 * 136, 136, sH + ynj * 32 * 136, 136, lane);
#pragma unroll
            for (int r = 0; r < 16; ++r) { const int ig = ymi * 32 + rowmap32(r, lane); yacc[r] += ad[r] + __expf(sAcs[ig * 16 + col]) * ao[r]; }
            if (d == 0 && hh < 7) {
#pragma unroll
                for (int k = 0; k < 2; ++k) {
                    const int idx = tid + k * 512;
                    xr[k] = *(const u32x4*)(xt + (size_t)(hh + 1) * 8192 + (idx >> 4) * 128 + (idx & 15) * 8);
                    h0r[k] = *(const u32x4*)(hin0 + (size_t)(hh + 1) * 8192 + idx * 8);
                }
            }
        }
        const float Dh = p.ssd_D[l * 16 + h];
        const int pl = ynj * 32 + (lane & 31);
#pragma unroll
        for (int r = 0; r < 16; ++r) { const int ig = ymi * 32 + rowmap32(r, lane); yacc[r] += Dh * bf2f(sXT[pl * 136 + ig]); }
        __syncthreads();
#pragma unroll
        for (int r = 0; r < 16; ++r) { const int ig = ymi * 32 + rowmap32(r, lane); sY[ig * 72 + pl] = f2bf(yacc[r]); }
        __syncthreads();
#pragma unroll
        for (int k = 0; k < 2; ++k) {
            const int idx = tid + k * 512, rr = idx >> 3, pk = idx & 7;
            const f32x8 yv = unpack8(*(const u32x4*)(sY + rr * 72 + pk * 8)), zv = unpack8(zr[k]);
            f32x8 o;
#pragma unroll
            for (int e = 0; e < 8; ++e) o[e] = yv[e] * siluf(zv[e]);
            *(u32x4*)(WS_MIX(p) + (tok0 + rr) * MIXW + 2048 + h * 64 + pk * 8) = pack8(o);
        }
        if (hh < 7) {
#pragma unroll
            for (int k = 0; k < 2; ++k) { const int idx = tid + k * 512; zr[k] = *(const u32x4*)(zt + (size_t)(idx >> 3) * LDP + (hh + 1) * 64 + (idx & 7) * 8); }
        }
    }
}
__device__ __forceinline__ void ssd_norm_phase(const Params& p, int l, int G) {
    const int lane = tidx() & 63, wave = tidx() >> 6;
    for (int row = blockIdx.x * 8 + wave; row < NTOK; row += G * 8) {
        bf16_t* rp = WS_MIX(p) + (size_t)row * MIXW + 2048;
        f32x8 v0 = unpack8(*(const u32x4*)(rp + lane * 8)), v1 = unpack8(*(const u32x4*)(rp + 512 + lane * 8));
        float ss = 0.f;
#pragma unroll
        for (int e = 0; e < 8; ++e) ss += v0[e] * v0[e] + v1[e] * v1[e];
        ss = wave_sum(ss);
        const float rstd = rsqrtf(ss * (1.f / 1024.f) + 1e-6f);
        const float* nw = p.ssd_norm_w + l * 1024;
#pragma unroll
        for (int e = 0; e < 8; ++e) { v0[e] = v0[e] * rstd * nw[lane * 8 + e]; v1[e] = v1[e] * rstd * nw[512 + lane * 8 + e]; }
        *(u32x4*)(rp + lane * 8) = pack8(v0); *(u32x4*)(rp + 512 + lane * 8) = pack8(v1);
    }
}

__device__ __forceinline__ void attn_item(const Params& p, int l, int item, unsigned char* shm) {
    const int tid = tidx(), lane = tid & 63, wave = tid >> 6, fr = lane & 15, fq = lane >> 4;
    const int hq = item & 7, bq = item >> 3, qblk = bq % NCH, b = bq / NCH, kh = hq >> 2;
    const bf16_t* P = WS_P(p);
    bf16_t* sK = (bf16_t*)shm; bf16_t* sVT = (bf16_t*)(shm + 34816); bf16_t* sPw = (bf16_t*)(shm + 69632) + wave * (16 * 136);
    const size_t tokq0 = (size_t)b * TPB + qblk * 128;
    bf16x8 aq[4];
#pragma unroll
    for (int kk = 0; kk < 4; ++kk) aq[kk] = *(const bf16x8*)(P + (tokq0 + wave * 16 + fr) * LDP + C_Q + hq * 128 + kk * 32 + 8 * fq);
    float m[4], ls[4]; f32x4 O[8];
    const float sink = p.att_sink[l * 8 + hq];
#pragma unroll
    for (int r = 0; r < 4; ++r) { m[r] = sink; ls[r] = 1.f; }
#pragma unroll
    for (int nd = 0; nd < 8; ++nd) O[nd] = (f32x4){0.f, 0.f, 0.f, 0.f};
    const int nlat = qblk - 2;
    const int kb_lo = nlat - 1 < 0 ? 0 : nlat - 1, kb_hi = nlat + 1 > 15 ? 15 : nlat + 1;
    const int ntl = qblk < 2 ? 2 : 2 + (kb_hi - kb_lo + 1);
    u32x4 kr[4], vr[4];
    {
        const bf16_t* kbase = P + ((size_t)b * TPB) * LDP + C_K + kh * 128;
#pragma unroll
        for (int k = 0; k < 4; ++k) { const int idx = tid + k * 512; kr[k] = *(const u32x4*)(kbase + (size_t)(idx >> 4) * LDP + (idx & 15) * 8); vr[k] = *(const u32x4*)(kbase + (C_V - C_K) + (size_t)(idx & 127) * LDP + (idx >> 7) * 8); }
    }
    for (int ti = 0; ti < ntl; ++ti) {
        const bool masked = ti >= 2; const int kb = kb_lo + (ti - 2);
        __syncthreads();
#pragma unroll
        for (int k = 0; k < 4; ++k) {
            const int idx = tid + k * 512;
            *(u32x4*)(sK + (idx >> 4) * 136 + (idx & 15) * 8) = kr[k];
            const u32x4 raw = vr[k];
            bf16_t* dp = sVT + ((idx >> 7) * 8) * 136 + (idx & 127);
            dp[0 * 136] = (bf16_t)(raw.x & 0xffffu); dp[1 * 136] = (bf16_t)(raw.x >> 16); dp[2 * 136] = (bf16_t)(raw.y & 0xffffu); dp[3 * 136] = (bf16_t)(raw.y >> 16);
            dp[4 * 136] = (bf16_t)(raw.z & 0xffffu); dp[5 * 136] = (bf16_t)(raw.z >> 16); dp[6 * 136] = (bf16_t)(raw.w & 0xffffu); dp[7 * 136] = (bf16_t)(raw.w >> 16);
        }
        if (ti + 1 < ntl) {
            const int tn = ti + 1, t0n = tn < 2 ? tn * 128 : 256 + (kb_lo + (tn - 2)) * 128;
            const bf16_t* kbase = P + ((size_t)b * TPB + t0n) * LDP + C_K + kh * 128;
#pragma unroll
            for (int k = 0; k < 4; ++k) { const int idx = tid + k * 512; kr[k] = *(const u32x4*)(kbase + (size_t)(idx >> 4) * LDP + (idx & 15) * 8); vr[k] = *(const u32x4*)(kbase + (C_V - C_K) + (size_t)(idx & 127) * LDP + (idx >> 7) * 8); }
        }
        __syncthreads();
        f32x4 s[8];
#pragma unroll
        for (int nt = 0; nt < 8; ++nt) {
            s[nt] = (f32x4){0.f, 0.f, 0.f, 0.f};
#pragma unroll
            for (int kk = 0; kk < 4; ++kk) { const bf16x8 bk = *(const bf16x8*)(sK + (nt * 16 + fr) * 136 + kk * 32 + 8 * fq); s[nt] = __builtin_amdgcn_mfma_f32_16x16x32_bf16(aq[kk], bk, s[nt], 0, 0, 0); }
        }
        if (masked) {
#pragma unroll
            for (int nt = 0; nt < 8; ++nt)
#pragma unroll
                for (int r = 0; r < 4; ++r) { const int rel = (nlat * 128 + wave * 16 + fq * 4 + r) - (kb * 128 + nt * 16 + fr); if (rel > 128 || rel < -128) s[nt][r] = -INFINITY; }
        }
        float alpha[4];
#pragma unroll
        for (int r = 0; r < 4; ++r) {
            float mx = s[0][r];
#pragma unroll
            for (int nt = 1; nt < 8; ++nt) mx = fmaxf(mx, s[nt][r]);
            mx = fmaxf(mx, __shfl_xor(mx, 1)); mx = fmaxf(mx, __shfl_xor(mx, 2)); mx = fmaxf(mx, __shfl_xor(mx, 4)); mx = fmaxf(mx, __shfl_xor(mx, 8));
            const float mn = fmaxf(m[r], mx);
            alpha[r] = __expf(m[r] - mn); m[r] = mn;
            float rs = 0.f;
#pragma unroll
            for (int nt = 0; nt < 8; ++nt) { const float pv = __expf(s[nt][r] - mn); s[nt][r] = pv; rs += pv; }
            rs += __shfl_xor(rs, 1); rs += __shfl_xor(rs, 2); rs += __shfl_xor(rs, 4); rs += __shfl_xor(rs, 8);
            ls[r] = ls[r] * alpha[r] + rs;
        }
#pragma unroll
        for (int nd = 0; nd < 8; ++nd) { O[nd].x *= alpha[0]; O[nd].y *= alpha[1]; O[nd].z *= alpha[2]; O[nd].w *= alpha[3]; }
#pragma unroll
        for (int nt = 0; nt < 8; ++nt)
#pragma unroll
            for (int r = 0; r < 4; ++r) sPw[(fq * 4 + r) * 136 + nt * 16 + fr] = f2bf(s[nt][r]);
        asm volatile("s_waitcnt lgkmcnt(0)" ::: "memory");
#pragma unroll
        for (int kk = 0; kk < 4; ++kk) {
            const bf16x8 ap = *(const bf16x8*)(sPw + fr * 136 + kk * 32 + 8 * fq);
#pragma unroll
            for (int nd = 0; nd < 8; ++nd) { const bf16x8 bv = *(const bf16x8*)(sVT + (nd * 16 + fr) * 136 + kk * 32 + 8 * fq); O[nd] = __builtin_amdgcn_mfma_f32_16x16x32_bf16(ap, bv, O[nd], 0, 0, 0); }
        }
    }
#pragma unroll
    for (int r = 0; r < 4; ++r) {
        const size_t tok = tokq0 + wave * 16 + fq * 4 + r;
        const float il = 1.f / ls[r];
#pragma unroll
        for (int nd = 0; nd < 8; ++nd) {
            const int dcol = hq * 128 + nd * 16 + fr;
            const float ag = bf2f(P[tok * LDP + C_AG + dcol]);
            WS_MIX(p)[tok * MIXW + 1024 + dcol] = f2bf(O[nd][r] * il * siluf(ag));
        }
    }
}


#define XB_TMO      128
#define XB_XCNT(j)  (256  + 64 * (j))
#define XB_XSUB(j)  (1280 + 64 * (j))
#define XB_XGEN(j)  (2304 + 64 * (j))
#define XB_TOP      3328
#define XB_TOPGEN   3392
#define XCD_BAR_WORDS 3456
#define XB_SPIN_CAP (1u << 18)
#define LAS __attribute__((address_space(3)))
__device__ __forceinline__ unsigned xb_ld(unsigned* p)              { return __hip_atomic_load(p, __ATOMIC_RELAXED, __HIP_MEMORY_SCOPE_AGENT); }
__device__ __forceinline__ unsigned xb_add(unsigned* p, unsigned v) { return __hip_atomic_fetch_add(p, v, __ATOMIC_RELAXED, __HIP_MEMORY_SCOPE_AGENT); }
__device__ __forceinline__ unsigned xb_xcc_id() { return (unsigned)__builtin_amdgcn_s_getreg((3 << 11) | 20) & 0xFu; }
#define XB_SPIN(cond, bar) do { unsigned _sp = 0; while (cond) { __builtin_amdgcn_s_sleep(1); \
    if ((++_sp & 255u) == 0u) { if (xb_ld(&(bar)[XB_TMO])) break; if (_sp > XB_SPIN_CAP) { atomicAdd(&(bar)[XB_TMO], 1u); break; } } } } while (0)
struct XcdBarrier { unsigned* bar; unsigned x; volatile LAS unsigned* st; };
__device__ __forceinline__ XcdBarrier xcd_barrier_post(unsigned* bar, volatile LAS unsigned* st) {
    XcdBarrier b; b.bar = bar; b.x = xb_xcc_id(); b.st = st;
    if (threadIdx.x == 0) (void)xb_add(&bar[XB_XCNT(b.x)], 1u);
    return b;
}
__device__ __forceinline__ void xcd_barrier_complete(unsigned* bar, unsigned x, unsigned& nloc, unsigned& nx) {
    const unsigned G = gridDim.x * gridDim.y * gridDim.z;
    unsigned sum, cnt, mine, sp = 0u;
    for (;;) {
        sum = 0u; cnt = 0u; mine = 0u;
#pragma unroll
        for (unsigned j = 0; j < 16; ++j) { const unsigned c = xb_ld(&bar[XB_XCNT(j)]); sum += c; cnt += (c > 0u) ? 1u : 0u; mine = (j == x) ? c : mine; }
        if (sum == G) break;
        __builtin_amdgcn_s_sleep(1);
        if ((++sp & 255u) == 0u) { if (xb_ld(&bar[XB_TMO])) break; if (sp > XB_SPIN_CAP) { atomicAdd(&bar[XB_TMO], 1u); break; } }
    }
    nloc = mine > 0u ? mine : 1u; nx = cnt > 0u ? cnt : 1u;
}
__device__ __forceinline__ void xcd_barrier(const XcdBarrier& b) {
    asm volatile("s_waitcnt vmcnt(0)" ::: "memory");
    __syncthreads();
    if (threadIdx.x == 0) {
        unsigned* bar = b.bar;
        __builtin_amdgcn_s_waitcnt(0);
        unsigned nloc = b.st[0], nx = b.st[1];
        if (nloc == 0u) { xcd_barrier_complete(bar, b.x, nloc, nx); b.st[0] = nloc; b.st[1] = nx; }
        const unsigned old = xb_add(&bar[XB_XSUB(b.x)], 1u);
        const unsigned gen = old / nloc;
        if (old + 1u == (gen + 1u) * nloc) {
            __builtin_amdgcn_fence(__ATOMIC_RELEASE, "agent");
            asm volatile("s_waitcnt vmcnt(0)" ::: "memory");
            const unsigned og = xb_add(&bar[XB_TOP], 1u);
            const unsigned tg = og / nx;
            if (og + 1u == (tg + 1u) * nx) xb_add(&bar[XB_TOPGEN], 1u);
            else XB_SPIN(xb_ld(&bar[XB_TOPGEN]) == tg, bar);
            __builtin_amdgcn_fence(__ATOMIC_ACQUIRE, "agent");
            xb_add(&bar[XB_XGEN(b.x)], 1u);
            asm volatile("s_waitcnt vmcnt(0)" ::: "memory");
        } else {
            XB_SPIN(xb_ld(&bar[XB_XGEN(b.x)]) == gen, bar);
            __builtin_amdgcn_fence(__ATOMIC_ACQUIRE, "agent");
            asm volatile("s_waitcnt vmcnt(0)" ::: "memory");
        }
    }
    __syncthreads();
}


#define QUEUE_LOOP(ctr, NITEMS, BODY) do { \
    volatile LAS unsigned* _mb = (volatile LAS unsigned*)(shm + 131072 + 8); \
    int it = bid; \
    while (it < (NITEMS)) { \
        unsigned _nx = 0u; if (threadIdx.x == 0) _nx = xb_add((ctr), 1u) + (unsigned)G; \
        BODY; \
        __syncthreads(); \
        if (threadIdx.x == 0) _mb[0] = _nx; \
        __syncthreads(); \
        it = (int)_mb[0]; \
    } } while (0)

__global__ __launch_bounds__(512) void mega(Params p) {
    extern __shared__ __attribute__((aligned(16))) unsigned char shm[];
    cg::grid_group grid = cg::this_grid();
    const int G = (int)gridDim.x, bid = (int)blockIdx.x;
    if (threadIdx.x < 4) ((volatile LAS unsigned*)(shm + 131072))[threadIdx.x] = 0u;
    __syncthreads();
    unsigned* qctr = (unsigned*)(p.ws + OFF_BAR) + 3584;
    const XcdBarrier xb = xcd_barrier_post((unsigned*)(p.ws + OFF_BAR), (volatile LAS unsigned*)(shm + 131072));
    for (int rep = 0; rep < 1 + DUP_P0; ++rep) phase0(p, shm, G);
    grid.sync();
#pragma unroll 1
    for (int l = 0; l < 4; ++l) {
        for (int rep = 0; rep < 1 + DUP_NORM; ++rep) norm_phase(p, l, G);
        xcd_barrier(xb);
        {
            pg8::Gemm g{WS_U(p), WS_WTIN(p) + (size_t)l * 7424 * 2048, NTOK, 7168, 2048};
            pg8::Order S; S.init(72, 28, G, bid, 0);
            EpiG1 E{WS_P(p)};
            for (int rep = 0; rep < 1 + DUP_G1; ++rep) pg8::gemm_phase<EpiG1, pg8::Order>((PG8_LAS unsigned char*)shm, g, S, E);
            {
                const int tq = tidx(), wave = tq >> 6, lane = tq & 63, fr = lane & 15, fq = lane >> 4;
                for (int wu = bid * 8 + wave; wu < NTOK / 16; wu += G * 8) {
                    const bf16_t* ap = WS_U(p) + (size_t)(wu * 16 + fr) * 2048 + 8 * fq;
                    const bf16_t* bp = WS_WTIN(p) + ((size_t)l * 7424 + 7168 + fr) * 2048 + 8 * fq;
                    f32x4 acc = (f32x4){0.f, 0.f, 0.f, 0.f};
#pragma unroll 8
                    for (int kk = 0; kk < 64; ++kk) { const bf16x8 a = *(const bf16x8*)(ap + kk * 32), bq = *(const bf16x8*)(bp + kk * 32); acc = __builtin_amdgcn_mfma_f32_16x16x32_bf16(a, bq, acc, 0, 0, 0); }
#pragma unroll
                    for (int r = 0; r < 4; ++r) WS_DTP(p)[(size_t)(wu * 16 + fq * 4 + r) * 16 + fr] = acc[r];
                }
            }
        }
        for (int rep = 0; rep < 1 + DUP_SYNC; ++rep) xcd_barrier(xb);
        for (int rep = 0; rep < 1 + DUP_E1; ++rep) {
            for (int it = bid; it < 144; it += G) prep_dt_item(p, l, it);
            for (int it = bid; it < 2880; it += G) prep_tile_item(p, l, it, shm);
            prep_elem(p, l, G);
        }
        { const int tq = tidx(), wave = tq >> 6, lane = tq & 63; for (int row = bid * 8 + wave; row < NTOK; row += G * 8) qkprep_row(p, l, row, lane); }
        xcd_barrier(xb);
        QUEUE_LOOP(qctr + (l * 3 + 0) * 64, 128 + 288, { if (it < 128) lru_sweep_item<0>(p, l, it, shm); else ssd_states_item(p, l, it - 128, shm); });
#if DUP_SWEEP
        __syncthreads(); for (int it = bid; it < 128; it += G) lru_sweep_item<0>(p, l, it, shm);
#endif
#if DUP_STATES
        __syncthreads(); for (int it = bid; it < 256; it += G) ssd_states_item(p, l, it, shm);
#endif
        xcd_barrier(xb);
        QUEUE_LOOP(qctr + (l * 3 + 1) * 64, 256 + 1152, { if (it < 256) ssd_recur_item(p, it); else attn_item(p, l, it - 256, shm); });
#if DUP_ATTQ
        __syncthreads(); QUEUE_LOOP(qctr + (12 + l * 3 + 1) * 64, 1152, { attn_item(p, l, it, shm); });
#endif
        xcd_barrier(xb);
        QUEUE_LOOP(qctr + (l * 3 + 2) * 64, 128 + 288, { if (it < 128) lru_sweep_item<1>(p, l, it, shm); else ssd_final_item(p, l, it - 128, shm); });
#if DUP_FINAL
        __syncthreads(); for (int it = bid; it < 256; it += G) ssd_final_item(p, l, it, shm);
#endif
        xcd_barrier(xb);
#ifndef SK_X4
        ssd_norm_phase(p, l, G);
#endif
        xcd_barrier(xb);
        {
            pg8::Gemm g{WS_MIX(p), WS_WTOUT(p) + (size_t)l * 2048 * 3072, NTOK, 2048, 3072};
            pg8::Order S; S.init(l == 3 ? 64 : 72, 8, G, bid, l == 3 ? 1 : 0);
            EpiG2 E{p, l};
#ifndef SK_G2
            pg8::gemm_phase<EpiG2, pg8::Order>((PG8_LAS unsigned char*)shm, g, S, E);
#endif
        }
        if (l < 3) xcd_barrier(xb);
    }
}

extern "C" void kernel_launch(void* const* d_in, const int* in_sizes, int n_in, void* d_out, int out_size, void* d_ws, size_t ws_size, hipStream_t stream) {
    static int grid = 0;
    if (grid == 0) {
        if (n_in != 25 || ws_size < WS_END) { fprintf(stderr, "kernel_launch: need 25 inputs and %zu bytes of workspace (got %d, %zu)\n", (size_t)WS_END, n_in, ws_size); grid = -1; return; }
        int dev = 0, cus = 0, per_cu = 0;
        hipGetDevice(&dev);
        hipDeviceGetAttribute(&cus, hipDeviceAttributeMultiprocessorCount, dev);
        if (hipFuncSetAttribute((const void*)mega, hipFuncAttributeMaxDynamicSharedMemorySize, LDS_BYTES) != hipSuccess) { fprintf(stderr, "kernel_launch: hipFuncSetAttribute failed\n"); grid = -1; return; }
        if (hipOccupancyMaxActiveBlocksPerMultiprocessor(&per_cu, (const void*)mega, 512, LDS_BYTES) != hipSuccess || per_cu < 1) { fprintf(stderr, "kernel_launch: occupancy query gave %d\n", per_cu); per_cu = 1; }
        (void)hipGetLastError();
        grid = cus * 1;
        if (grid <= 0) grid = 256;
    }
    if (grid < 0) return;
    Params p{};
    const float** pf = (const float**)&p;
    for (int i = 0; i < 25; ++i) pf[i] = (const float*)d_in[i];
    p.out = (float*)d_out; p.ws = (unsigned char*)d_ws;
    if (hipMemsetAsync((char*)d_ws + OFF_BAR, 0, 32768, stream) != hipSuccess) { fprintf(stderr, "kernel_launch: memset of barrier words failed\n"); return; }
    void* args[] = {&p};
    hipError_t e = hipLaunchCooperativeKernel((const void*)mega, dim3(grid), dim3(512), args, LDS_BYTES, stream);
    if (e != hipSuccess) fprintf(stderr, "cooperative launch failed: %s (grid %d)\n", hipGetErrorString(e), grid);
}
```

Measured before the change: 6.547 ms.

## Pre-transpose V tiles, vectorize epilogues, batch loads, and use lighter LDS barriers

Adds a pre-transposed V buffer written by the prep-tile phase, so attention loads V^T tiles directly instead of scattering scalar transposes into LDS. The attention and SSD-final epilogues stage output through LDS and write with vectorized gating. Several smaller changes come with it: prep_elem is unrolled to issue three items' loads before computing, ssd_recur prefetches all chunk states up front, weight transpose and modulation loops are vectorized or unrolled, and __syncthreads is replaced with an LDS-only waitcnt+barrier. The new VT workspace and the extra prep-tile items add memory traffic, and the larger register arrays may reduce occupancy.

```diff
diff --git a/kernel.hip b/kernel.hip
--- a/kernel.hip
+++ b/kernel.hip
@@ -16,6 +16,8 @@
 #define DUP_SWEEP 0
 #define DUP_STATES 0
 #define DUP_FINAL 0
+#define AMODE 0
+#define FMODE 0
 #define DUP_X1Q 0
 #define DUP_ATTQ 0
 #define DUP_X3Q 0
@@ -167,7 +169,7 @@
                  SZ_AL = (size_t)8 * 2 * 18 * 16 * 4, SZ_SUM = (size_t)8 * 2 * 18 * 1024 * 4;
 constexpr size_t OFF_WTIN = 0, OFF_WTOUT = OFF_WTIN + SZ_WTIN, OFF_MOD = OFF_WTOUT + SZ_WTOUT, OFF_U = OFF_MOD + SZ_MOD, OFF_P = OFF_U + SZ_U, OFF_MIX = OFF_P + SZ_P,
                  OFF_XB = OFF_MIX + SZ_MIX, OFF_ST = OFF_XB + SZ_XB, OFF_AL = OFF_ST + SZ_ST, OFF_SUMA = OFF_AL + SZ_AL, OFF_SUMB = OFF_SUMA + SZ_SUM, OFF_BAR = OFF_SUMB + SZ_SUM, OFF_SBC = OFF_BAR + 32768, OFF_SBT = OFF_SBC + (size_t)NTOK * 512 * 2, OFF_DTA = OFF_SBT + (size_t)8 * 18 * 2 * 16384 * 2,
-                 OFF_ACS = OFF_DTA + (size_t)NTOK * 32 * 4, OFF_HINL = OFF_ACS + (size_t)NTOK * 32 * 4, OFF_GW = OFF_HINL + SZ_SUM, OFF_DTP = OFF_GW + (size_t)4 * 16 * 16384 * 2, WS_END = OFF_DTP + (size_t)NTOK * 16 * 4;
+                 OFF_ACS = OFF_DTA + (size_t)NTOK * 32 * 4, OFF_HINL = OFF_ACS + (size_t)NTOK * 32 * 4, OFF_GW = OFF_HINL + SZ_SUM, OFF_DTP = OFF_GW + (size_t)4 * 16 * 16384 * 2, OFF_VT = OFF_DTP + (size_t)NTOK * 16 * 4, WS_END = OFF_VT + (size_t)8 * 18 * 2 * 16384 * 2;
 constexpr size_t OFF_LXC = OFF_U, OFF_SXT = OFF_U + (size_t)NTOK * 1024 * 2;
 constexpr int LDS_BYTES = 131072 + 16;
 
@@ -197,6 +199,7 @@
 #define WS_HINL(p) ((float*)((p).ws + OFF_HINL))
 #define WS_GW(p) ((bf16_t*)((p).ws + OFF_GW))
 #define WS_DTP(p) ((float*)((p).ws + OFF_DTP))
+#define WS_VT(p) ((bf16_t*)((p).ws + OFF_VT))
 
 __device__ __forceinline__ float bf2f(bf16_t v) { return __uint_as_float(((unsigned)v) << 16); }
 __device__ __forceinline__ bf16_t f2bf(float f) { return (bf16_t)(cvt_pk_bf16(f, 0.f) & 0xffffu); }
@@ -215,6 +218,7 @@
     return f;
 }
 __device__ __forceinline__ u32x4 pack8(const f32x8 f) { u32x4 w; w.x = cvt_pk_bf16(f[0], f[1]); w.y = cvt_pk_bf16(f[2], f[3]); w.z = cvt_pk_bf16(f[4], f[5]); w.w = cvt_pk_bf16(f[6], f[7]); return w; }
+__device__ __forceinline__ void lds_barrier() { asm volatile("s_waitcnt lgkmcnt(0)" ::: "memory"); __builtin_amdgcn_s_barrier(); asm volatile("" ::: "memory"); }
 __device__ __forceinline__ int chunk_at(int d, int pos) { return d == 0 ? pos : (pos < 2 ? 1 - pos : 19 - pos); }
 __device__ __forceinline__ int pos_of(int d, int c) { return d == 0 ? c : (c < 2 ? 1 - c : 19 - c); }
 __device__ __forceinline__ int rowmap32(int reg, int lane) { return (reg & 3) + 8 * (reg >> 2) + 4 * (lane >> 5); }
@@ -265,9 +269,12 @@
 
 __device__ __forceinline__ void transpose_item(const float* W, int K, int N, int nblk, bf16_t* WT, float* scr, int item, int lane) {
     const int kb = item / nblk, nb = item % nblk, k0 = 64 * kb, n0 = 32 * nb;
-    const int n = n0 + (lane & 31);
-#pragma unroll 8
-    for (int i = 0; i < 32; ++i) { const int kk = 2 * i + (lane >> 5); scr[kk * 33 + (lane & 31)] = (n < N) ? W[(size_t)(k0 + kk) * N + n] : 0.f; }
+    const int c4 = lane & 7, r8 = lane >> 3, n = n0 + c4 * 4;
+    f32x4 tv[8];
+#pragma unroll
+    for (int i = 0; i < 8; ++i) tv[i] = (n < N) ? *(const f32x4*)(W + (size_t)(k0 + i * 8 + r8) * N + n) : (f32x4){0.f, 0.f, 0.f, 0.f};
+#pragma unroll
+    for (int i = 0; i < 8; ++i) { float* d = scr + (i * 8 + r8) * 33 + c4 * 4; d[0] = tv[i].x; d[1] = tv[i].y; d[2] = tv[i].z; d[3] = tv[i].w; }
     asm volatile("s_waitcnt lgkmcnt(0)" ::: "memory");
     const int c = lane & 7;
 #pragma unroll
@@ -292,7 +299,7 @@
 #pragma unroll
         for (int r = 0; r < 9; ++r) acc[r] = (f32x4){0.f, 0.f, 0.f, 0.f};
         const float* wp = p.ada_w + ((size_t)l * 2048 + wave * 256) * 6144 + cgp * 256 + lane * 4;
-#pragma unroll 4
+#pragma unroll 16
         for (int kk = 0; kk < 256; ++kk) {
             const f32x4 wv = *(const f32x4*)(wp + (size_t)kk * 6144);
             const int k = wave * 256 + kk;
@@ -423,7 +430,7 @@
     bf16_t* sOut = (bf16_t*)(shm + 106496);
     const int mi = wave & 3, nj = wave >> 2, cl = nj * 32 + (lane & 31), cgl = j * 64 + cl;
     const float ba = p.lru_ga_b[(l * 2 + D) * 1024 + cgl], bx = p.lru_gx_b[(l * 2 + D) * 1024 + cgl], sp = softplusf(-p.lru_lambda[(l * 2 + D) * 1024 + cgl]);
-    __syncthreads();
+    lds_barrier();
     {
         u32x4 wr2[2];
 #pragma unroll
@@ -458,7 +465,7 @@
                 if (D == 1) { lgr[k] = *(const u32x4*)(WS_P(p) + (tokn + (idx >> 3)) * LDP + C_LG + j * 64 + (idx & 7) * 8); hfr[k] = *(const u32x4*)(WS_MIX(p) + (tokn + (idx >> 3)) * MIXW + j * 64 + (idx & 7) * 8); }
             }
         }
-        __syncthreads();
+        lds_barrier();
         {
             f32x16 ga, gx;
 #pragma unroll
@@ -474,14 +481,14 @@
                 sA[tl * 64 + cl] = a; sB[tl * 64 + cl] = mult * ig * xv;
             }
         }
-        __syncthreads();
+        lds_barrier();
         {
             float A = 1.f, Bc = 0.f;
 #pragma unroll
             for (int q = 0; q < 16; ++q) { const int tl = seg * 16 + (D == 0 ? q : 15 - q); const float a = sA[tl * 64 + ch], bb = sB[tl * 64 + ch]; A = a * A; Bc = a * Bc + bb; }
             sSA[seg * 64 + ch] = A; sSB[seg * 64 + ch] = Bc;
         }
-        __syncthreads();
+        lds_barrier();
         {
             float h = carry, cn = carry;
             const int myord = D == 0 ? seg : 7 - seg;
@@ -491,7 +498,7 @@
 #pragma unroll
             for (int q = 0; q < 16; ++q) { const int tl = seg * 16 + (D == 0 ? q : 15 - q); h = sA[tl * 64 + ch] * h + sB[tl * 64 + ch]; sOut[tl * 72 + ch] = f2bf(h); }
         }
-        __syncthreads();
+        lds_barrier();
 #pragma unroll
         for (int k = 0; k < 2; ++k) {
             const int idx = tid + k * 512, rr = idx >> 3, ck = idx & 7;
@@ -511,45 +518,96 @@
 
 __device__ __forceinline__ void prep_elem(const Params& p, int l, int G) {
     const int gt = (int)blockIdx.x * 512 + tidx(), NT = G * 512;
-    for (int idx = gt; idx < NTOK * 192; idx += NT) {
-        const int tok = idx / 192, cgi = idx % 192, b = tok / TPB, t = tok % TPB;
-        const int lo = t < 256 ? 0 : 256, hi = t < 256 ? 256 : TPB;
-        int col, CS; const float *cw, *cb; bf16_t* dst; bool act;
-        if (cgi < 128) { col = C_LX + cgi * 8; cw = p.lru_conv_w + l * 4096 + cgi * 8; CS = 1024; cb = p.lru_conv_b + l * 1024 + cgi * 8; act = false; dst = WS_LXC(p) + (size_t)tok * 1024 + cgi * 8; }
-        else { const int c2 = (cgi - 128) * 8; col = C_XBC + 1024 + c2; cw = p.ssd_conv_w + l * 6144 + 1024 + c2; CS = 1536; cb = p.ssd_conv_b + l * 1536 + 1024 + c2; act = true; dst = WS_SBC(p) + (size_t)tok * 512 + c2; }
-        const bf16_t* src = WS_P(p) + (size_t)b * TPB * LDP + col;
-        u32x4 raw[4];
-#pragma unroll
-        for (int k = 0; k < 4; ++k) { const int tt = t - 2 + k; raw[k] = (tt >= lo && tt < hi) ? *(const u32x4*)(src + (size_t)tt * LDP) : (u32x4){0u, 0u, 0u, 0u}; }
-        const f32x4 b0 = *(const f32x4*)cb, b1 = *(const f32x4*)(cb + 4);
-        f32x8 acc; acc[0] = b0.x; acc[1] = b0.y; acc[2] = b0.z; acc[3] = b0.w; acc[4] = b1.x; acc[5] = b1.y; acc[6] = b1.z; acc[7] = b1.w;
-#pragma unroll
-        for (int k = 0; k < 4; ++k) {
-            const f32x8 v = unpack8(raw[k]);
-            const f32x4 w0 = *(const f32x4*)(cw + k * CS), w1 = *(const f32x4*)(cw + k * CS + 4);
-            acc[0] += w0.x * v[0]; acc[1] += w0.y * v[1]; acc[2] += w0.z * v[2]; acc[3] += w0.w * v[3];
-            acc[4] += w1.x * v[4]; acc[5] += w1.y * v[5]; acc[6] += w1.z * v[6]; acc[7] += w1.w * v[7];
-        }
-        if (act) {
-#pragma unroll
-            for (int e = 0; e < 8; ++e) acc[e] = siluf(acc[e]);
-        }
-        *(u32x4*)dst = pack8(acc);
+    constexpr int NI = NTOK * 192, U = 3;
+    for (int base = gt; base < NI; base += NT * U) {
+        u32x4 raw[U][4];
+#pragma unroll
+        for (int u = 0; u < U; ++u) {
+            const int idx = base + u * NT;
+            if (idx < NI) {
+                const int tok = idx / 192, cgi = idx % 192, b = tok / TPB, t = tok % TPB;
+                const int lo = t < 256 ? 0 : 256, hi = t < 256 ? 256 : TPB;
+                const int col = cgi < 128 ? C_LX + cgi * 8 : C_XBC + 1024 + (cgi - 128) * 8;
+                const bf16_t* src = WS_P(p) + (size_t)b * TPB * LDP + col;
+#pragma unroll
+                for (int k = 0; k < 4; ++k) { const int tt = t - 2 + k; raw[u][k] = (tt >= lo && tt < hi) ? *(const u32x4*)(src + (size_t)tt * LDP) : (u32x4){0u, 0u, 0u, 0u}; }
+            }
+        }
+#pragma unroll
+        for (int u = 0; u < U; ++u) {
+            const int idx = base + u * NT;
+            if (idx < NI) {
+                const int tok = idx / 192, cgi = idx % 192;
+                int CS; const float *cw, *cb; bf16_t* dst; bool act;
+                if (cgi < 128) { cw = p.lru_conv_w + l * 4096 + cgi * 8; CS = 1024; cb = p.lru_conv_b + l * 1024 + cgi * 8; act = false; dst = WS_LXC(p) + (size_t)tok * 1024 + cgi * 8; }
+                else { const int c2 = (cgi - 128) * 8; cw = p.ssd_conv_w + l * 6144 + 1024 + c2; CS = 1536; cb = p.ssd_conv_b + l * 1536 + 1024 + c2; act = true; dst = WS_SBC(p) + (size_t)tok * 512 + c2; }
+                const f32x4 b0 = *(const f32x4*)cb, b1 = *(const f32x4*)(cb + 4);
+                f32x8 acc; acc[0] = b0.x; acc[1] = b0.y; acc[2] = b0.z; acc[3] = b0.w; acc[4] = b1.x; acc[5] = b1.y; acc[6] = b1.z; acc[7] = b1.w;
+#pragma unroll
+                for (int k = 0; k < 4; ++k) {
+                    const f32x8 v = unpack8(raw[u][k]);
+                    const f32x4 w0 = *(const f32x4*)(cw + k * CS), w1 = *(const f32x4*)(cw + k * CS + 4);
+                    acc[0] += w0.x * v[0]; acc[1] += w0.y * v[1]; acc[2] += w0.z * v[2]; acc[3] += w0.w * v[3];
+                    acc[4] += w1.x * v[4]; acc[5] += w1.y * v[5]; acc[6] += w1.z * v[6]; acc[7] += w1.w * v[7];
+                }
+                if (act) {
+#pragma unroll
+                    for (int e = 0; e < 8; ++e) acc[e] = siluf(acc[e]);
+                }
+                *(u32x4*)dst = pack8(acc);
+            }
+        }
     }
 }
 __device__ __forceinline__ void prep_tile_item(const Params& p, int l, int item, unsigned char* shm) {
     const int tid = tidx();
-    const int t20 = item % 20, bc = item / 20, c = bc % NCH, b = bc / NCH, t0 = c * 128;
+    const int t24 = item % 24, bc = item / 24, c = bc % NCH, b = bc / NCH, t0 = c * 128;
     const bf16_t* Pb = WS_P(p) + (size_t)b * TPB * LDP;
     bf16_t* sT = (bf16_t*)shm;
-    int ch0; bf16_t* dst;
-    if (t20 < 16) { ch0 = t20 * 64; dst = WS_SXT(p) + ((size_t)((b * 18 + c) * 16 + t20)) * 8192; }
-    else { const int q = t20 - 16, g = q >> 1, nh = q & 1; ch0 = 1024 + g * 128 + nh * 64; dst = WS_SBT(p) + ((size_t)((b * 18 + c) * 2 + g)) * 16384 + (size_t)nh * 64 * 128; }
-    __syncthreads();
-    stage_conv_tile<64, true, true>(sT, 136, Pb, t0, C_XBC + ch0, p.ssd_conv_w + l * 6144 + ch0, 1536, p.ssd_conv_b + l * 1536 + ch0, tid);
-    __syncthreads();
-#pragma unroll
-    for (int k = 0; k < 2; ++k) { const int idx = tid + k * 512, r = idx >> 4, ck = idx & 15; *(u32x4*)(dst + r * 128 + ck * 8) = *(const u32x4*)(sT + r * 136 + ck * 8); }
+    int col0, ch0 = 0; bf16_t* dst; const bool conv = t24 < 20;
+    if (t24 < 16) { ch0 = t24 * 64; col0 = C_XBC + ch0; dst = WS_SXT(p) + ((size_t)((b * 18 + c) * 16 + t24)) * 8192; }
+    else if (t24 < 20) { const int q = t24 - 16, g = q >> 1, nh = q & 1; ch0 = 1024 + g * 128 + nh * 64; col0 = C_XBC + ch0; dst = WS_SBT(p) + ((size_t)((b * 18 + c) * 2 + g)) * 16384 + (size_t)nh * 64 * 128; }
+    else { const int q = t24 - 20, kh = q >> 1, dh = q & 1; col0 = C_V + kh * 128 + dh * 64; dst = WS_VT(p) + ((size_t)((b * 18 + c) * 2 + kh)) * 16384 + (size_t)dh * 64 * 128; }
+    const int lo = t0 < 256 ? 0 : 256, hi = t0 < 256 ? 256 : TPB;
+    const float* cw = p.ssd_conv_w + l * 6144 + ch0; const float* cb = p.ssd_conv_b + l * 1536 + ch0;
+    u32x4 raw[2][4];
+#pragma unroll
+    for (int k = 0; k < 2; ++k) {
+        const int idx = tid + k * 512, cgi = idx & 7, t = t0 + (idx >> 3);
+        if (conv) {
+#pragma unroll
+            for (int q = 0; q < 4; ++q) { const int tt = t - 2 + q; raw[k][q] = (tt >= lo && tt < hi) ? *(const u32x4*)(Pb + (size_t)tt * LDP + col0 + cgi * 8) : (u32x4){0u, 0u, 0u, 0u}; }
+        } else raw[k][2] = *(const u32x4*)(Pb + (size_t)t * LDP + col0 + cgi * 8);
+    }
+    lds_barrier();
+#pragma unroll
+    for (int k = 0; k < 2; ++k) {
+        const int idx = tid + k * 512, cgi = idx & 7, tl = idx >> 3;
+        f32x8 acc;
+        if (conv) {
+            const f32x4 b0 = *(const f32x4*)(cb + cgi * 8), b1 = *(const f32x4*)(cb + cgi * 8 + 4);
+            acc[0] = b0.x; acc[1] = b0.y; acc[2] = b0.z; acc[3] = b0.w; acc[4] = b1.x; acc[5] = b1.y; acc[6] = b1.z; acc[7] = b1.w;
+#pragma unroll
+            for (int q = 0; q < 4; ++q) {
+                const f32x8 v = unpack8(raw[k][q]);
+                const f32x4 w0 = *(const f32x4*)(cw + q * 1536 + cgi * 8), w1 = *(const f32x4*)(cw + q * 1536 + cgi * 8 + 4);
+                acc[0] += w0.x * v[0]; acc[1] += w0.y * v[1]; acc[2] += w0.z * v[2]; acc[3] += w0.w * v[3];
+                acc[4] += w1.x * v[4]; acc[5] += w1.y * v[5]; acc[6] += w1.z * v[6]; acc[7] += w1.w * v[7];
+            }
+#pragma unroll
+            for (int e = 0; e < 8; ++e) acc[e] = siluf(acc[e]);
+        } else acc = unpack8(raw[k][2]);
+#pragma unroll
+        for (int e = 0; e < 8; ++e) sT[(cgi * 8 + e) * 130 + tl] = f2bf(acc[e]);
+    }
+    lds_barrier();
+#pragma unroll
+    for (int k = 0; k < 2; ++k) {
+        const int idx = tid + k * 512, r = idx >> 4, ck = idx & 15;
+        const unsigned* sp = (const unsigned*)(sT + r * 130 + ck * 8);
+        u32x4 o; o.x = sp[0]; o.y = sp[1]; o.z = sp[2]; o.w = sp[3];
+        *(u32x4*)(dst + r * 128 + ck * 8) = o;
+    }
 }
 __device__ __forceinline__ void prep_dt_item(const Params& p, int l, int item) {
     const int tid = tidx();
@@ -580,7 +638,7 @@
     float* sDt = (float*)(shm + 69632); float* sAcs = (float*)(shm + 77824); bf16_t* sO = (bf16_t*)(shm + 86016); float* sWg = (float*)(shm + 120832);
     const bf16_t* xt = WS_SXT(p) + ((size_t)((b * 18 + c) * 16 + g * 8)) * 8192;
     const bf16_t* btp = WS_SBT(p) + ((size_t)((b * 18 + c) * 2 + g)) * 16384;
-    __syncthreads();
+    lds_barrier();
     {
         const size_t o = ((size_t)(b * 18 + c) * 128 + (tid >> 2)) * 32 + g * 16 + (tid & 3) * 4;
         const f32x4 vdt = *(const f32x4*)(WS_DTA(p) + o), vac = *(const f32x4*)(WS_ACS(p) + o);
@@ -594,7 +652,7 @@
     u32x4 xr[2];
 #pragma unroll
     for (int k = 0; k < 2; ++k) { const int idx = tid + k * 512; xr[k] = *(const u32x4*)(xt + (idx >> 4) * 128 + (idx & 15) * 8); }
-    __syncthreads();
+    lds_barrier();
 #pragma unroll
     for (int k = 0; k < 4; ++k) { const int idx = tid + k * 512, jj = idx >> 4, col = idx & 15; const float al = (col & 1) == 0 ? sAcs[127 * 16 + col] : sAcs[col]; sWg[col * 128 + jj] = __expf(al - sAcs[jj * 16 + col]) * sDt[jj * 16 + col]; }
 #pragma unroll 1
@@ -605,7 +663,7 @@
 #pragma unroll
             for (int k = 0; k < 2; ++k) { const int idx = tid + k * 512; xn[k] = *(const u32x4*)(xt + (size_t)(hh + 1) * 8192 + (idx >> 4) * 128 + (idx & 15) * 8); }
         }
-        __syncthreads();
+        lds_barrier();
 #pragma unroll
         for (int k = 0; k < 2; ++k) {
             const int idx = tid + k * 512, pp = idx >> 4, j8 = (idx & 15) * 8;
@@ -618,7 +676,7 @@
                 *(u32x4*)(sXw + d * 8704 + pp * 136 + j8) = pack8(o);
             }
         }
-        __syncthreads();
+        lds_barrier();
         const int mi = wave & 1, nj = wave >> 1;
 #pragma unroll
         for (int d = 0; d < 2; ++d) {
@@ -629,7 +687,7 @@
 #pragma unroll
             for (int r = 0; r < 16; ++r) sO[d * 8704 + (mi * 32 + rowmap32(r, lane)) * 136 + nj * 32 + (lane & 31)] = f2bf(acc[r]);
         }
-        __syncthreads();
+        lds_barrier();
 #pragma unroll
         for (int d = 0; d < 2; ++d) {
             bf16_t* base = WS_ST(p) + ((size_t)((b * 2 + d) * 18 + c) * 16 + h) * 8192;
@@ -642,18 +700,27 @@
 __device__ __forceinline__ void ssd_recur_item(const Params& p, int item) {
     const int tid = tidx();
     const int d = item & 1, h = (item >> 1) & 15, b = item >> 5;
+    u32x4 s0[NCH], s1[NCH]; float ev[NCH];
+#pragma unroll
+    for (int pos = 0; pos < NCH; ++pos) {
+        const int c = chunk_at(d, pos);
+        const bf16_t* ptr = WS_ST(p) + ((size_t)((b * 2 + d) * 18 + c) * 16 + h) * 8192 + tid * 16;
+        s0[pos] = *(const u32x4*)ptr; s1[pos] = *(const u32x4*)(ptr + 8);
+        ev[pos] = WS_AL(p)[((b * 2 + d) * 18 + c) * 16 + h];
+    }
     f32x8 h0, h1;
 #pragma unroll
     for (int e = 0; e < 8; ++e) { h0[e] = 0.f; h1[e] = 0.f; }
+#pragma unroll
     for (int pos = 0; pos < NCH; ++pos) {
         const int c = chunk_at(d, pos);
         bf16_t* ptr = WS_ST(p) + ((size_t)((b * 2 + d) * 18 + c) * 16 + h) * 8192 + tid * 16;
-        const f32x8 s0 = unpack8(*(const u32x4*)ptr), s1 = unpack8(*(const u32x4*)(ptr + 8));
-        const float e = __expf(WS_AL(p)[((b * 2 + d) * 18 + c) * 16 + h]);
         *(u32x4*)ptr = pack8(h0); *(u32x4*)(ptr + 8) = pack8(h1);
-        h0 = h0 * e + s0; h1 = h1 * e + s1;
-    }
-}
+        const float e = __expf(ev[pos]);
+        h0 = h0 * e + unpack8(s0[pos]); h1 = h1 * e + unpack8(s1[pos]);
+    }
+}
+template <int MODE>
 __device__ __forceinline__ void ssd_final_item(const Params& p, int l, int item, unsigned char* shm) {
     const int tid = tidx(), lane = tid & 63, wave = tid >> 6;
     const int g = item & 1, bc = item >> 1, c = bc % NCH, b = bc / NCH, t0 = c * 128;
@@ -665,7 +732,7 @@
     const bf16_t* zt = WS_P(p) + tok0 * LDP + C_Z + g * 512;
     const bf16_t* hin0 = WS_ST(p) + ((size_t)((b * 2 + 0) * 18 + c) * 16 + g * 8) * 8192;
     const bf16_t* hin1 = WS_ST(p) + ((size_t)((b * 2 + 1) * 18 + c) * 16 + g * 8) * 8192;
-    __syncthreads();
+    lds_barrier();
     u32x4 xr[2], zr[2], h0r[2];
     {
         const size_t o = ((size_t)(b * 18 + c) * 128 + (tid >> 2)) * 32 + g * 16 + (tid & 3) * 4;
@@ -684,7 +751,7 @@
 #pragma unroll
         for (int k = 0; k < 4; ++k) { const int idx = tid + k * 512; *(u32x4*)(sC + (idx >> 4) * 136 + (idx & 15) * 8) = cr[k]; *(u32x4*)(sBW + (idx >> 4) * 136 + (idx & 15) * 8) = br[k]; }
     }
-    __syncthreads();
+    lds_barrier();
     const int cmi = wave >> 1, cnj0 = (wave & 1) * 2;
     f32x16 cb0, cb1;
 #pragma unroll
@@ -695,7 +762,7 @@
 #pragma unroll 1
     for (int hh = 0; hh < 8; ++hh) {
         const int h = g * 8 + hh;
-        __syncthreads();
+        lds_barrier();
 #pragma unroll
         for (int k = 0; k < 2; ++k) { const int idx = tid + k * 512; *(u32x4*)(sXT + (idx >> 4) * 136 + (idx & 15) * 8) = xr[k]; *(u32x4*)(sH + (idx >> 4) * 136 + (idx & 15) * 8) = h0r[k]; }
         u32x4 h1r[2];
@@ -708,29 +775,35 @@
         for (int d = 0; d < 2; ++d) {
             const int col = hh * 2 + d;
             if (d == 1) {
-                __syncthreads();
+                lds_barrier();
 #pragma unroll
                 for (int k = 0; k < 2; ++k) { const int idx = tid + k * 512; *(u32x4*)(sH + (idx >> 4) * 136 + (idx & 15) * 8) = h1r[k]; }
             }
-#pragma unroll
-            for (int tt = 0; tt < 2; ++tt) {
-                const int jg = (cnj0 + tt) * 32 + (lane & 31);
-                const float acj = sAcs[jg * 16 + col], dtj = sDt[jg * 16 + col];
-#pragma unroll
-                for (int r = 0; r < 16; ++r) {
-                    const int ig = cmi * 32 + rowmap32(r, lane);
-                    const bool valid = d == 0 ? (jg <= ig) : (jg >= ig);
-                    const float cbv = tt == 0 ? cb0[r] : cb1[r];
-                    const float val = valid ? cbv * __expf(sAcs[ig * 16 + col] - acj) * dtj : 0.f;
-                    sBW[ig * 136 + jg] = f2bf(val);
+            if (MODE < 2) {
+                float aci[16];
+#pragma unroll
+                for (int r = 0; r < 16; ++r) aci[r] = sAcs[(cmi * 32 + rowmap32(r, lane)) * 16 + col];
+#pragma unroll
+                for (int tt = 0; tt < 2; ++tt) {
+                    const int jg = (cnj0 + tt) * 32 + (lane & 31);
+                    const float acj = sAcs[jg * 16 + col], dtj = sDt[jg * 16 + col];
+                    const int dj0 = jg - cmi * 32 - 4 * (lane >> 5), dj = d == 0 ? dj0 : -dj0;
+#pragma unroll
+                    for (int r = 0; r < 16; ++r) {
+                        const int ro = (r & 3) + 8 * (r >> 2);
+                        const int sd = d == 0 ? dj - ro : dj + ro;
+                        float arg = aci[r] - acj; arg = sd <= 0 ? arg : -INFINITY;
+                        const float cbv = tt == 0 ? cb0[r] : cb1[r];
+                        sBW[(cmi * 32 + rowmap32(r, lane)) * 136 + jg] = f2bf(cbv * __expf(arg) * dtj);
+                    }
                 }
             }
-            __syncthreads();
+            lds_barrier();
             f32x16 ad, ao;
 #pragma unroll
             for (int r = 0; r < 16; ++r) { ad[r] = 0.f; ao[r] = 0.f; }
-            mm32<128>(ad, sBW + ymi * 32 * 136, 136, sXT + ynj * 32 * 136, 136, lane);
-            mm32<128>(ao, sC + ymi * 32 * 136, 136, sH + ynj * 32 * 136, 136, lane);
+            if (MODE < 3) { mm32<128>(ad, sBW + ymi * 32 * 136, 136, sXT + ynj * 32 * 136, 136, lane);
+            mm32<128>(ao, sC + ymi * 32 * 136, 136, sH + ynj * 32 * 136, 136, lane); }
 #pragma unroll
             for (int r = 0; r < 16; ++r) { const int ig = ymi * 32 + rowmap32(r, lane); yacc[r] += ad[r] + __expf(sAcs[ig * 16 + col]) * ao[r]; }
             if (d == 0 && hh < 7) {
@@ -746,10 +819,10 @@
         const int pl = ynj * 32 + (lane & 31);
 #pragma unroll
         for (int r = 0; r < 16; ++r) { const int ig = ymi * 32 + rowmap32(r, lane); yacc[r] += Dh * bf2f(sXT[pl * 136 + ig]); }
-        __syncthreads();
+        lds_barrier();
 #pragma unroll
         for (int r = 0; r < 16; ++r) { const int ig = ymi * 32 + rowmap32(r, lane); sY[ig * 72 + pl] = f2bf(yacc[r]); }
-        __syncthreads();
+        lds_barrier();
 #pragma unroll
         for (int k = 0; k < 2; ++k) {
             const int idx = tid + k * 512, rr = idx >> 3, pk = idx & 7;
@@ -757,7 +830,7 @@
             f32x8 o;
 #pragma unroll
             for (int e = 0; e < 8; ++e) o[e] = yv[e] * siluf(zv[e]);
-            *(u32x4*)(WS_MIX(p) + (tok0 + rr) * MIXW + 2048 + h * 64 + pk * 8) = pack8(o);
+            if (MODE < 1) *(u32x4*)(WS_MIX(p) + (tok0 + rr) * MIXW + 2048 + h * 64 + pk * 8) = pack8(o); else asm volatile("" :: "v"(o[0]), "v"(o[7]));
         }
         if (hh < 7) {
 #pragma unroll
@@ -782,6 +855,7 @@
     }
 }
 
+template <int MODE>
 __device__ __forceinline__ void attn_item(const Params& p, int l, int item, unsigned char* shm) {
     const int tid = tidx(), lane = tid & 63, wave = tid >> 6, fr = lane & 15, fq = lane >> 4;
     const int hq = item & 7, bq = item >> 3, qblk = bq % NCH, b = bq / NCH, kh = hq >> 2;
@@ -801,36 +875,35 @@
     const int kb_lo = nlat - 1 < 0 ? 0 : nlat - 1, kb_hi = nlat + 1 > 15 ? 15 : nlat + 1;
     const int ntl = qblk < 2 ? 2 : 2 + (kb_hi - kb_lo + 1);
     u32x4 kr[4], vr[4];
+    const bf16_t* vtb = WS_VT(p) + ((size_t)(b * 18) * 2 + kh) * 16384;
     {
         const bf16_t* kbase = P + ((size_t)b * TPB) * LDP + C_K + kh * 128;
 #pragma unroll
-        for (int k = 0; k < 4; ++k) { const int idx = tid + k * 512; kr[k] = *(const u32x4*)(kbase + (size_t)(idx >> 4) * LDP + (idx & 15) * 8); vr[k] = *(const u32x4*)(kbase + (C_V - C_K) + (size_t)(idx & 127) * LDP + (idx >> 7) * 8); }
+        for (int k = 0; k < 4; ++k) { const int idx = tid + k * 512; kr[k] = *(const u32x4*)(kbase + (size_t)(idx >> 4) * LDP + (idx & 15) * 8); vr[k] = *(const u32x4*)(vtb + idx * 8); }
     }
     for (int ti = 0; ti < ntl; ++ti) {
         const bool masked = ti >= 2; const int kb = kb_lo + (ti - 2);
-        __syncthreads();
+        lds_barrier();
 #pragma unroll
         for (int k = 0; k < 4; ++k) {
             const int idx = tid + k * 512;
             *(u32x4*)(sK + (idx >> 4) * 136 + (idx & 15) * 8) = kr[k];
-            const u32x4 raw = vr[k];
-            bf16_t* dp = sVT + ((idx >> 7) * 8) * 136 + (idx & 127);
-            dp[0 * 136] = (bf16_t)(raw.x & 0xffffu); dp[1 * 136] = (bf16_t)(raw.x >> 16); dp[2 * 136] = (bf16_t)(raw.y & 0xffffu); dp[3 * 136] = (bf16_t)(raw.y >> 16);
-            dp[4 * 136] = (bf16_t)(raw.z & 0xffffu); dp[5 * 136] = (bf16_t)(raw.z >> 16); dp[6 * 136] = (bf16_t)(raw.w & 0xffffu); dp[7 * 136] = (bf16_t)(raw.w >> 16);
+            *(u32x4*)(sVT + (idx >> 4) * 136 + (idx & 15) * 8) = vr[k];
         }
         if (ti + 1 < ntl) {
             const int tn = ti + 1, t0n = tn < 2 ? tn * 128 : 256 + (kb_lo + (tn - 2)) * 128;
             const bf16_t* kbase = P + ((size_t)b * TPB + t0n) * LDP + C_K + kh * 128;
-#pragma unroll
-            for (int k = 0; k < 4; ++k) { const int idx = tid + k * 512; kr[k] = *(const u32x4*)(kbase + (size_t)(idx >> 4) * LDP + (idx & 15) * 8); vr[k] = *(const u32x4*)(kbase + (C_V - C_K) + (size_t)(idx & 127) * LDP + (idx >> 7) * 8); }
-        }
-        __syncthreads();
+            const bf16_t* vtn = vtb + (size_t)(t0n >> 7) * 32768;
+#pragma unroll
+            for (int k = 0; k < 4; ++k) { const int idx = tid + k * 512; kr[k] = *(const u32x4*)(kbase + (size_t)(idx >> 4) * LDP + (idx & 15) * 8); vr[k] = *(const u32x4*)(vtn + idx * 8); }
+        }
+        lds_barrier();
         f32x4 s[8];
 #pragma unroll
         for (int nt = 0; nt < 8; ++nt) {
             s[nt] = (f32x4){0.f, 0.f, 0.f, 0.f};
 #pragma unroll
-            for (int kk = 0; kk < 4; ++kk) { const bf16x8 bk = *(const bf16x8*)(sK + (nt * 16 + fr) * 136 + kk * 32 + 8 * fq); s[nt] = __builtin_amdgcn_mfma_f32_16x16x32_bf16(aq[kk], bk, s[nt], 0, 0, 0); }
+            for (int kk = 0; kk < 4; ++kk) if (MODE < 4) { const bf16x8 bk = *(const bf16x8*)(sK + (nt * 16 + fr) * 136 + kk * 32 + 8 * fq); s[nt] = __builtin_amdgcn_mfma_f32_16x16x32_bf16(aq[kk], bk, s[nt], 0, 0, 0); }
         }
         if (masked) {
 #pragma unroll
@@ -838,7 +911,8 @@
 #pragma unroll
                 for (int r = 0; r < 4; ++r) { const int rel = (nlat * 128 + wave * 16 + fq * 4 + r) - (kb * 128 + nt * 16 + fr); if (rel > 128 || rel < -128) s[nt][r] = -INFINITY; }
         }
-        float alpha[4];
+        float alpha[4] = {1.f, 1.f, 1.f, 1.f};
+        if (MODE < 3) {
 #pragma unroll
         for (int r = 0; r < 4; ++r) {
             float mx = s[0][r];
@@ -853,30 +927,40 @@
             rs += __shfl_xor(rs, 1); rs += __shfl_xor(rs, 2); rs += __shfl_xor(rs, 4); rs += __shfl_xor(rs, 8);
             ls[r] = ls[r] * alpha[r] + rs;
         }
+        }
 #pragma unroll
         for (int nd = 0; nd < 8; ++nd) { O[nd].x *= alpha[0]; O[nd].y *= alpha[1]; O[nd].z *= alpha[2]; O[nd].w *= alpha[3]; }
 #pragma unroll
         for (int nt = 0; nt < 8; ++nt)
 #pragma unroll
-            for (int r = 0; r < 4; ++r) sPw[(fq * 4 + r) * 136 + nt * 16 + fr] = f2bf(s[nt][r]);
+            for (int r = 0; r < 4; ++r) if (MODE < 2) sPw[(fq * 4 + r) * 136 + nt * 16 + fr] = f2bf(s[nt][r]);
         asm volatile("s_waitcnt lgkmcnt(0)" ::: "memory");
 #pragma unroll
-        for (int kk = 0; kk < 4; ++kk) {
+        for (int kk = 0; kk < 4; ++kk) if (MODE < 2) {
             const bf16x8 ap = *(const bf16x8*)(sPw + fr * 136 + kk * 32 + 8 * fq);
 #pragma unroll
             for (int nd = 0; nd < 8; ++nd) { const bf16x8 bv = *(const bf16x8*)(sVT + (nd * 16 + fr) * 136 + kk * 32 + 8 * fq); O[nd] = __builtin_amdgcn_mfma_f32_16x16x32_bf16(ap, bv, O[nd], 0, 0, 0); }
         }
     }
+    u32x4 agr[4];
+#pragma unroll
+    for (int k = 0; k < 4; ++k) { const int idx = tid + k * 512; agr[k] = *(const u32x4*)(P + (tokq0 + (idx >> 4)) * LDP + C_AG + hq * 128 + (idx & 15) * 8); }
+    lds_barrier();
 #pragma unroll
     for (int r = 0; r < 4; ++r) {
-        const size_t tok = tokq0 + wave * 16 + fq * 4 + r;
-        const float il = 1.f / ls[r];
-#pragma unroll
-        for (int nd = 0; nd < 8; ++nd) {
-            const int dcol = hq * 128 + nd * 16 + fr;
-            const float ag = bf2f(P[tok * LDP + C_AG + dcol]);
-            WS_MIX(p)[tok * MIXW + 1024 + dcol] = f2bf(O[nd][r] * il * siluf(ag));
-        }
+        const float il = __builtin_amdgcn_rcpf(ls[r]);
+#pragma unroll
+        for (int nd = 0; nd < 8; ++nd) sK[(wave * 16 + fq * 4 + r) * 136 + nd * 16 + fr] = f2bf(O[nd][r] * il);
+    }
+    lds_barrier();
+#pragma unroll
+    for (int k = 0; k < 4; ++k) {
+        const int idx = tid + k * 512, rr = idx >> 4, ck = idx & 15;
+        const f32x8 ov = unpack8(*(const u32x4*)(sK + rr * 136 + ck * 8)), gv = unpack8(agr[k]);
+        f32x8 o;
+#pragma unroll
+        for (int e = 0; e < 8; ++e) o[e] = ov[e] * siluf(gv[e]);
+        if (MODE < 1) *(u32x4*)(WS_MIX(p) + (tokq0 + rr) * MIXW + 1024 + hq * 128 + ck * 8) = pack8(o); else asm volatile("" :: "v"(o[0]), "v"(o[7]));
     }
 }
 
@@ -991,7 +1075,7 @@
         for (int rep = 0; rep < 1 + DUP_SYNC; ++rep) xcd_barrier(xb);
         for (int rep = 0; rep < 1 + DUP_E1; ++rep) {
             for (int it = bid; it < 144; it += G) prep_dt_item(p, l, it);
-            for (int it = bid; it < 2880; it += G) prep_tile_item(p, l, it, shm);
+            for (int it = bid; it < 3456; it += G) prep_tile_item(p, l, it, shm);
             prep_elem(p, l, G);
         }
         { const int tq = tidx(), wave = tq >> 6, lane = tq & 63; for (int row = bid * 8 + wave; row < NTOK; row += G * 8) qkprep_row(p, l, row, lane); }
@@ -1004,14 +1088,14 @@
         __syncthreads(); for (int it = bid; it < 256; it += G) ssd_states_item(p, l, it, shm);
 #endif
         xcd_barrier(xb);
-        QUEUE_LOOP(qctr + (l * 3 + 1) * 64, 256 + 1152, { if (it < 256) ssd_recur_item(p, it); else attn_item(p, l, it - 256, shm); });
+        QUEUE_LOOP(qctr + (l * 3 + 1) * 64, 256 + 1152, { if (it < 256) ssd_recur_item(p, it); else attn_item<0>(p, l, it - 256, shm); });
 #if DUP_ATTQ
-        __syncthreads(); QUEUE_LOOP(qctr + (12 + l * 3 + 1) * 64, 1152, { attn_item(p, l, it, shm); });
+        __syncthreads(); QUEUE_LOOP(qctr + (12 + l * 3 + 1) * 64, 1152, { attn_item<AMODE>(p, l, it, shm); });
 #endif
         xcd_barrier(xb);
-        QUEUE_LOOP(qctr + (l * 3 + 2) * 64, 128 + 288, { if (it < 128) lru_sweep_item<1>(p, l, it, shm); else ssd_final_item(p, l, it - 128, shm); });
+        QUEUE_LOOP(qctr + (l * 3 + 2) * 64, 128 + 288, { if (it < 128) lru_sweep_item<1>(p, l, it, shm); else ssd_final_item<0>(p, l, it - 128, shm); });
 #if DUP_FINAL
-        __syncthreads(); for (int it = bid; it < 256; it += G) ssd_final_item(p, l, it, shm);
+        __syncthreads(); for (int it = bid; it < 256; it += G) ssd_final_item<FMODE>(p, l, it, shm);
 #endif
         xcd_barrier(xb);
 #ifndef SK_X4
```

Measured after the change: 6.187 ms. -5.5%, faster.
